# Optimization experiments

Measured on AMD Instinct MI355X. Metric: run time of the kernel, lower is better.

Reference implementation:

```python
"""One inference step (prompt group + sample group, shared weights) of a 2-layer hybrid decoder trunk.

Layer 0 (even): HGRN2 gated linear recurrence heads || short gated-conv channel groups, one combined
input projection whose columns are partitioned among both mixers, outputs concatenated into one
output projection. Layer 1 (odd): Mamba-2 SSD mixer (grouped B/C, causal depthwise conv, SiLU gate).
Every layer: adaLN(c)-modulated pre-RMSNorm token mixer + adaLN(c)-modulated pre-RMSNorm
squared-ReLU MLP, plain residual adds; one final RMSNorm. No positional encoding (order is carried
by the recurrences and causal convolutions).

Inputs:
  x_prompt (BATCH, SEQ, D_MODEL), x_sample (DEC_BATCH, DEC_SEQ, D_MODEL)
  c_prompt (BATCH, D_MODEL), c_sample (DEC_BATCH, D_MODEL)
  state_hgrn      (N_A_LAYERS, DEC_BATCH, A_HEADS, A_DK, A_DV)
  state_shortconv (N_A_LAYERS, DEC_BATCH, SC_WIDTH-1, B_WIDTH)
  state_ssm       (N_C_LAYERS, DEC_BATCH, M_HEADS, M_HEADDIM, M_STATE)
  state_mconv     (N_C_LAYERS, DEC_BATCH, M_CONV-1, M_CONV_DIM)
  then weights.
Returns the tuple:
  (y_prompt (BATCH, SEQ, D_MODEL), y_sample (DEC_BATCH, DEC_SEQ, D_MODEL),
   hgrn_prompt (N_A_LAYERS, BATCH, A_HEADS, A_DK, A_DV), hgrn_sample (N_A_LAYERS, DEC_BATCH, ...),
   shortconv_prompt (N_A_LAYERS, BATCH, SC_WIDTH-1, B_WIDTH), shortconv_sample (N_A_LAYERS, DEC_BATCH, ...),
   ssm_prompt (N_C_LAYERS, BATCH, M_HEADS, M_HEADDIM, M_STATE), ssm_sample (N_C_LAYERS, DEC_BATCH, ...),
   mconv_prompt (N_C_LAYERS, BATCH, M_CONV-1, M_CONV_DIM), mconv_sample (N_C_LAYERS, DEC_BATCH, ...))
No mixer keeps a position-indexed cache, so PAST_LEN / PAGE_SIZE do not enter any shape and there
is no page_table.
"""
import jax, jax.numpy as jnp
from jax import lax
import numpy as np

D_MODEL = 1024
BATCH = 8
SEQ = 2048
DEPTH = 2
DEC_BATCH = 128
DEC_SEQ = 1

N_A_LAYERS = (DEPTH + 1) // 2
N_C_LAYERS = DEPTH // 2

A_HEADS = 4
A_DK = 128
A_DV = 128
A_KW = A_HEADS * A_DK
A_WIDTH = A_HEADS * A_DV
A_CHUNK = 32
B_WIDTH = D_MODEL - A_WIDTH
SC_WIDTH = 3
EVEN_SPLITS = (A_KW, 2 * A_KW, 2 * A_KW + A_WIDTH, 2 * A_KW + 2 * A_WIDTH,
               2 * A_KW + 2 * A_WIDTH + B_WIDTH, 2 * A_KW + 2 * A_WIDTH + 2 * B_WIDTH)
IN_EVEN = 2 * A_KW + 2 * A_WIDTH + 3 * B_WIDTH

M_INNER = 2 * D_MODEL
M_HEADDIM = 64
M_HEADS = M_INNER // M_HEADDIM
M_STATE = 128
M_GROUPS = 4
M_HPG = M_HEADS // M_GROUPS
M_CONV = 4
M_CHUNK = 64
M_GN = M_GROUPS * M_STATE
M_CONV_DIM = M_INNER + 2 * M_GN
IN_ODD = M_INNER + M_CONV_DIM + M_HEADS

D_FF = 4 * D_MODEL
EPS = 1e-6


def rmsnorm(x, g):
    xf = x.astype(jnp.float32)
    y = xf * lax.rsqrt(jnp.mean(xf * xf, axis=-1, keepdims=True) + EPS)
    return (y * g.astype(jnp.float32)).astype(x.dtype)


def causal_dwconv(u, buf, w):
    full = jnp.concatenate([buf.astype(u.dtype), u], axis=1)
    T = u.shape[1]
    W = w.shape[0]
    out = sum(full[:, k:k + T] * w[k] for k in range(W))
    return out, full[:, full.shape[1] - (W - 1):]


def gla_chunked(q, k, v, logf, chunk):
    Bn, T, H, K = q.shape
    V = v.shape[-1]
    n = T // chunk
    r = lambda a: a.reshape(Bn, n, chunk, H, a.shape[-1]).astype(jnp.float32)
    q, k, v, logf = r(q), r(k), r(v), r(logf)
    b = jnp.cumsum(logf, axis=2)
    b_last = b[:, :, -1:]
    qd = q * jnp.exp(b)
    kd = k * jnp.exp(-b)
    mask = jnp.tril(jnp.ones((chunk, chunk), bool))
    att = jnp.where(mask, jnp.einsum('bnihk,bnjhk->bnhij', qd, kd), 0.0)
    o_intra = jnp.einsum('bnhij,bnjhv->bnihv', att, v)
    dS = jnp.einsum('bnjhk,bnjhv->bnhkv', k * jnp.exp(b_last - b), v)
    decay = jnp.exp(b_last[:, :, 0])

    def step(S, inp):
        d, ds = inp
        return d[..., None] * S + ds, S

    S_fin, S_in = lax.scan(step, jnp.zeros((Bn, H, K, V), jnp.float32),
                           (jnp.moveaxis(decay, 1, 0), jnp.moveaxis(dS, 1, 0)))
    S_in = jnp.moveaxis(S_in, 0, 1)
    o_inter = jnp.einsum('bnihk,bnhkv->bnihv', qd, S_in)
    return (o_intra + o_inter).reshape(Bn, T, H, V), S_fin


def gla_recurrent(q, k, v, logf, S0):
    def step(S, inp):
        qt, kt, vt, lft = inp
        S = jnp.exp(lft)[..., None] * S + kt[..., None] * vt[..., None, :]
        return S, jnp.einsum('bhk,bhkv->bhv', qt, S)

    xs = tuple(jnp.moveaxis(a.astype(jnp.float32), 1, 0) for a in (q, k, v, logf))
    S, o = lax.scan(step, S0.astype(jnp.float32), xs)
    return jnp.moveaxis(o, 0, 1), S


def ssd_chunked(x, dt, A, Bm, Cm, chunk):
    Bn, T, G, R, P = x.shape
    N = Bm.shape[-1]
    n = T // chunk
    x = x.reshape(Bn, n, chunk, G, R, P)
    dt = dt.reshape(Bn, n, chunk, G, R)
    Bm = Bm.reshape(Bn, n, chunk, G, N)
    Cm = Cm.reshape(Bn, n, chunk, G, N)
    cs = jnp.cumsum(dt * A, axis=2)
    seg = cs[:, :, :, None] - cs[:, :, None, :]
    mask = jnp.tril(jnp.ones((chunk, chunk), bool))[:, :, None, None]
    decay_ij = jnp.exp(jnp.where(mask, seg, -jnp.inf))
    cb = jnp.einsum('bnigs,bnjgs->bnijg', Cm, Bm)
    wts = cb[..., None] * decay_ij * dt[:, :, None]
    y_diag = jnp.einsum('bnijgr,bnjgrp->bnigrp', wts, x)
    cs_last = cs[:, :, -1:]
    xw = x * (jnp.exp(cs_last - cs) * dt)[..., None]
    dS = jnp.einsum('bnjgs,bnjgrp->bngrps', Bm, xw)
    chunk_decay = jnp.exp(cs_last[:, :, 0])

    def step(S, inp):
        d, ds = inp
        return d[..., None, None] * S + ds, S

    S_fin, S_in = lax.scan(step, jnp.zeros((Bn, G, R, P, N), jnp.float32),
                           (jnp.moveaxis(chunk_decay, 1, 0), jnp.moveaxis(dS, 1, 0)))
    S_in = jnp.moveaxis(S_in, 0, 1)
    y_off = jnp.einsum('bnigs,bngrps->bnigrp', Cm, S_in) * jnp.exp(cs)[..., None]
    return (y_diag + y_off).reshape(Bn, T, G, R, P), S_fin


def ssd_recurrent(x, dt, A, Bm, Cm, S0):
    def step(S, inp):
        xt, dtt, Bt, Ct = inp
        S = (jnp.exp(dtt * A)[..., None, None] * S
             + (dtt[..., None] * xt)[..., None] * Bt[:, :, None, None, :])
        return S, jnp.einsum('bgs,bgrps->bgrp', Ct, S)

    xs = tuple(jnp.moveaxis(a, 1, 0) for a in (x, dt, Bm, Cm))
    S, y = lax.scan(step, S0, xs)
    return jnp.moveaxis(y, 0, 1), S


def even_mixer(h, sc_buf, hgrn_state, w_in, lb, gnorm_w, sc_w, w_out, prompt):
    Bn, T, _ = h.shape
    proj = h @ w_in
    q, fz, iv, go, bg, cg, hv = jnp.split(proj, EVEN_SPLITS, axis=-1)
    f = lb + (1.0 - lb) * jax.nn.sigmoid(fz.astype(jnp.float32))
    hs = lambda a, d: a.reshape(Bn, T, A_HEADS, d)
    qh = hs(q.astype(jnp.float32), A_DK)
    kh = hs(1.0 - f, A_DK)
    lf = hs(jnp.log(f), A_DK)
    vh = hs(iv.astype(jnp.float32), A_DV)
    if prompt:
        o, S = gla_chunked(qh, kh, vh, lf, A_CHUNK)
    else:
        o, S = gla_recurrent(qh, kh, vh, lf, hgrn_state)
    o = rmsnorm(o, gnorm_w) * jax.nn.silu(hs(go.astype(jnp.float32), A_DV))
    o_a = o.reshape(Bn, T, A_WIDTH).astype(h.dtype)
    if sc_buf is None:
        sc_buf = jnp.zeros((Bn, SC_WIDTH - 1, B_WIDTH), h.dtype)
    conv, new_sc = causal_dwconv(cg * hv, sc_buf, sc_w)
    o_b = bg * conv
    out = jnp.concatenate([o_a, o_b], axis=-1) @ w_out
    return out, S, new_sc


def mamba_mixer(h, conv_buf, ssm_state, w_in, conv_w, conv_b, dt_bias, a_log, d_skip, norm_w, w_out, prompt):
    Bn, T, _ = h.shape
    z, xbc, dt_raw = jnp.split(h @ w_in, (M_INNER, M_INNER + M_CONV_DIM), axis=-1)
    if conv_buf is None:
        conv_buf = jnp.zeros((Bn, M_CONV - 1, M_CONV_DIM), h.dtype)
    xbc, new_buf = causal_dwconv(xbc, conv_buf, conv_w)
    xbc = jax.nn.silu(xbc + conv_b)
    xs, Bm, Cm = jnp.split(xbc.astype(jnp.float32), (M_INNER, M_INNER + M_GN), axis=-1)
    xs = xs.reshape(Bn, T, M_GROUPS, M_HPG, M_HEADDIM)
    Bm = Bm.reshape(Bn, T, M_GROUPS, M_STATE)
    Cm = Cm.reshape(Bn, T, M_GROUPS, M_STATE)
    dt = jax.nn.softplus(dt_raw.astype(jnp.float32) + dt_bias.astype(jnp.float32))
    dt = dt.reshape(Bn, T, M_GROUPS, M_HPG)
    A = -jnp.exp(a_log.astype(jnp.float32)).reshape(M_GROUPS, M_HPG)
    if prompt:
        y, S = ssd_chunked(xs, dt, A, Bm, Cm, M_CHUNK)
    else:
        S0 = ssm_state.astype(jnp.float32).reshape(Bn, M_GROUPS, M_HPG, M_HEADDIM, M_STATE)
        y, S = ssd_recurrent(xs, dt, A, Bm, Cm, S0)
    y = y + d_skip.astype(jnp.float32).reshape(M_GROUPS, M_HPG)[..., None] * xs
    y = y.reshape(Bn, T, M_INNER) * jax.nn.silu(z.astype(jnp.float32))
    y = rmsnorm(y.reshape(Bn, T, M_GROUPS, M_INNER // M_GROUPS),
                norm_w.reshape(M_GROUPS, M_INNER // M_GROUPS)).reshape(Bn, T, M_INNER)
    out = y.astype(h.dtype) @ w_out
    return out, S.reshape(Bn, M_HEADS, M_HEADDIM, M_STATE), new_buf


def trunk(x, c, st_hgrn, st_sc, st_ssm, st_mconv, params, prompt):
    (ada_w, ada_b, norm_mix, norm_mlp, norm_final, w_in_even, hgrn_lb, hgrn_gnorm, sc_w, w_out_even,
     w_in_odd, mconv_w, mconv_b, dt_bias, a_log, d_skip, m_norm, w_out_odd, mlp_w1, mlp_w2) = params
    p_lb = jax.nn.softmax(hgrn_lb.astype(jnp.float32), axis=0)
    lbs = jnp.cumsum(p_lb, axis=0) - p_lb[0]
    hg_l, sc_l, ssm_l, mc_l = [], [], [], []
    for l in range(DEPTH):
        j = l // 2
        mod = jax.nn.silu(c) @ ada_w[l] + ada_b[l]
        sh1, s1, g1, sh2, s2, g2 = jnp.split(mod[:, None, :], 6, axis=-1)
        h = rmsnorm(x, norm_mix[l]) * (1.0 + s1) + sh1
        if l % 2 == 0:
            out, S, buf = even_mixer(h, None if prompt else st_sc[j], None if prompt else st_hgrn[j],
                                     w_in_even[j], lbs[j + 1], hgrn_gnorm[j], sc_w[j], w_out_even[j], prompt)
            hg_l.append(S.astype(x.dtype))
            sc_l.append(buf.astype(x.dtype))
        else:
            out, S, buf = mamba_mixer(h, None if prompt else st_mconv[j], None if prompt else st_ssm[j],
                                      w_in_odd[j], mconv_w[j], mconv_b[j], dt_bias[j], a_log[j], d_skip[j],
                                      m_norm[j], w_out_odd[j], prompt)
            ssm_l.append(S.astype(x.dtype))
            mc_l.append(buf.astype(x.dtype))
        x = x + g1 * out
        h = rmsnorm(x, norm_mlp[l]) * (1.0 + s2) + sh2
        x = x + g2 * (jnp.square(jax.nn.relu(h @ mlp_w1[l])) @ mlp_w2[l])
    y = rmsnorm(x, norm_final)
    return y, jnp.stack(hg_l), jnp.stack(sc_l), jnp.stack(ssm_l), jnp.stack(mc_l)


def setup_inputs(seed: int = 0) -> dict:
    key = jax.random.key(seed)
    ks = jax.random.split(key, 32)
    nrm = lambda k, shape, s: jax.random.normal(k, shape, jnp.float32) * s
    dt0 = jnp.exp(jax.random.uniform(ks[20], (N_C_LAYERS, M_HEADS), jnp.float32)
                  * (np.log(0.1) - np.log(0.001)) + np.log(0.001))
    return {
        'x_prompt': nrm(ks[0], (BATCH, SEQ, D_MODEL), 1.0),
        'x_sample': nrm(ks[1], (DEC_BATCH, DEC_SEQ, D_MODEL), 1.0),
        'c_prompt': nrm(ks[2], (BATCH, D_MODEL), 1.0),
        'c_sample': nrm(ks[3], (DEC_BATCH, D_MODEL), 1.0),
        'state_hgrn': nrm(ks[4], (N_A_LAYERS, DEC_BATCH, A_HEADS, A_DK, A_DV), 0.3),
        'state_shortconv': nrm(ks[5], (N_A_LAYERS, DEC_BATCH, SC_WIDTH - 1, B_WIDTH), 1.0),
        'state_ssm': nrm(ks[6], (N_C_LAYERS, DEC_BATCH, M_HEADS, M_HEADDIM, M_STATE), 0.3),
        'state_mconv': nrm(ks[7], (N_C_LAYERS, DEC_BATCH, M_CONV - 1, M_CONV_DIM), 1.0),
        'ada_w': nrm(ks[8], (DEPTH, D_MODEL, 6 * D_MODEL), 0.5 * D_MODEL ** -0.5),
        'ada_b': nrm(ks[9], (DEPTH, 6 * D_MODEL), 0.02),
        'norm_mix': 1.0 + nrm(ks[10], (DEPTH, D_MODEL), 0.02),
        'norm_mlp': 1.0 + nrm(ks[11], (DEPTH, D_MODEL), 0.02),
        'norm_final': 1.0 + nrm(ks[12], (D_MODEL,), 0.02),
        'w_in_even': nrm(ks[13], (N_A_LAYERS, D_MODEL, IN_EVEN), D_MODEL ** -0.5),
        'hgrn_lb': nrm(ks[14], (N_A_LAYERS + 1, A_KW), 0.1),
        'hgrn_gnorm': 1.0 + nrm(ks[15], (N_A_LAYERS, A_DV), 0.02),
        'sc_w': nrm(ks[16], (N_A_LAYERS, SC_WIDTH, B_WIDTH), SC_WIDTH ** -0.5),
        'w_out_even': nrm(ks[17], (N_A_LAYERS, D_MODEL, D_MODEL), D_MODEL ** -0.5),
        'w_in_odd': nrm(ks[18], (N_C_LAYERS, D_MODEL, IN_ODD), D_MODEL ** -0.5),
        'mconv_w': nrm(ks[19], (N_C_LAYERS, M_CONV, M_CONV_DIM), M_CONV ** -0.5),
        'mconv_b': nrm(ks[21], (N_C_LAYERS, M_CONV_DIM), 0.02),
        'dt_bias': dt0 + jnp.log(-jnp.expm1(-dt0)),
        'a_log': jnp.log(jax.random.uniform(ks[22], (N_C_LAYERS, M_HEADS), jnp.float32, 1.0, 16.0)),
        'd_skip': 1.0 + nrm(ks[23], (N_C_LAYERS, M_HEADS), 0.1),
        'm_norm': 1.0 + nrm(ks[24], (N_C_LAYERS, M_INNER), 0.02),
        'w_out_odd': nrm(ks[25], (N_C_LAYERS, M_INNER, D_MODEL), M_INNER ** -0.5),
        'mlp_w1': nrm(ks[26], (DEPTH, D_MODEL, D_FF), D_MODEL ** -0.5),
        'mlp_w2': nrm(ks[27], (DEPTH, D_FF, D_MODEL), D_FF ** -0.5),
    }


def reference(x_prompt, x_sample, c_prompt, c_sample, state_hgrn, state_shortconv, state_ssm, state_mconv,
              ada_w, ada_b, norm_mix, norm_mlp, norm_final, w_in_even, hgrn_lb, hgrn_gnorm, sc_w, w_out_even,
              w_in_odd, mconv_w, mconv_b, dt_bias, a_log, d_skip, m_norm, w_out_odd, mlp_w1, mlp_w2):
    params = (ada_w, ada_b, norm_mix, norm_mlp, norm_final, w_in_even, hgrn_lb, hgrn_gnorm, sc_w, w_out_even,
              w_in_odd, mconv_w, mconv_b, dt_bias, a_log, d_skip, m_norm, w_out_odd, mlp_w1, mlp_w2)
    y_prompt, hg_p, sc_p, ssm_p, mc_p = trunk(x_prompt, c_prompt, None, None, None, None, params, True)
    y_sample, hg_s, sc_s, ssm_s, mc_s = trunk(x_sample, c_sample, state_hgrn, state_shortconv,
                                              state_ssm, state_mconv, params, False)
    return (y_prompt, y_sample, hg_p, hg_s, sc_p, sc_s, ssm_p, ssm_s, mc_p, mc_s)
```

## Files before the change

kernel.hip:

```cpp
#include <hip/hip_runtime.h>
#include <cstdio>
#include <cstdint>
namespace pg8 {
#define PG8_LAS __attribute__((address_space(3)))
typedef unsigned short bf16_t;
typedef short bf16x8 __attribute__((ext_vector_type(8)));
typedef float f32x4 __attribute__((ext_vector_type(4)));
typedef unsigned u32x4 __attribute__((ext_vector_type(4)));
constexpr int BM = 256, BK = 64, HALF = 128, HTB = HALF * BK * 2  , STAGE_BYTES = 8 * HTB, NXCD = 8, WGM = 8;

__host__ __device__ __forceinline__ int lds_byte(int r, int c) { const int st = (r >> 4) * 2 + (c >> 5), rr = r & 15, cc = c & 31, ob = rr * 64 + cc * 2; return st * 1024 + (ob ^ (((ob >> 9) & 1) << 5)); }
__host__ __device__ __forceinline__ void stage_rc(int b, int& R, int& C) { const int st = b / 1024, sb = b % 1024, swz = sb ^ (((sb >> 9) & 1) << 5); R = (st >> 1) * 16 + swz / 64; C = (st & 1) * 32 + (swz % 64) / 2; }
__host__ __device__ __forceinline__ int perm32(int rho) { const int n = rho >> 4, i = rho & 15; return 8 * (i >> 2) + 4 * n + (i & 3); }

struct Unit { int pm, pn; };
struct Gemm { const bf16_t* A; const bf16_t* Bt; int M, N, K; };

struct StaticOrder {
    int nM, nN, nwg, G, c;
    __host__ __device__ void init(int M, int N, int G_, int c_) { nM = M / BM; nN = N / BM; nwg = nM * nN; G = G_; c = c_; }
    __host__ __device__ bool next(int i, Unit& u) const {
        const long L = (long)i * G + c; if (L >= nwg) return false;
        int wgid = (int)L; { const int q = nwg / NXCD, r = nwg % NXCD, xcd = wgid % NXCD, off = wgid / NXCD; wgid = (xcd < r ? xcd * (q + 1) : r * (q + 1) + (xcd - r) * q) + off; }
        const int nig = WGM * nN, gid = wgid / nig, fm = gid * WGM, gsz = (nM - fm) < WGM ? (nM - fm) : WGM;
        u.pm = fm + ((wgid % nig) % gsz); u.pn = (wgid % nig) / gsz; return true;
    }
    __device__ __forceinline__ void a_ready(const Unit&) const {}
    __device__ __forceinline__ void done(const Unit&) const {}
};

__device__ __forceinline__ unsigned cvt_pk_bf16(float lo, float hi) { unsigned r; asm volatile("v_cvt_pk_bf16_f32 %0, %1, %2" : "=v"(r) : "v"(lo), "v"(hi)); return r; }

constexpr int ROWS_P = 16384, ROWS_T = 16512;
__device__ __forceinline__ int mod_row(int row) { return row < ROWS_P ? (row >> 11) : (row - ROWS_P + 8); }

template <int ACT> struct EpiBf16 {
    static constexpr bool PERM = true, AFTER_DRAIN = false;
    bf16_t* O; int ldc; const float* rs; const float* cb; int ldcb;
    __device__ __forceinline__ void operator()(const f32x4 (&acc)[2][2][4][2], const Unit& u, int wr, int wc, int fr, int fq) const {
        const int row0 = u.pm * BM + wr * 64 + fr; const int col0 = u.pn * BM + wc * 32 + 8 * fq;
        const float* cbr = cb + (size_t)(u.pm >> 3) * ldcb + col0;
        f32x4 cv[2][2];
#pragma unroll
        for (int bj = 0; bj < 2; ++bj) { cv[bj][0] = *(const f32x4*)(cbr + bj * HALF); cv[bj][1] = *(const f32x4*)(cbr + bj * HALF + 4); }
#pragma unroll
        for (int ai = 0; ai < 2; ++ai)
#pragma unroll
            for (int m = 0; m < 4; ++m) { const int row = row0 + ai * HALF + m * 16; bf16_t* rowp = O + (size_t)row * ldc + col0;
                const float rstd = __builtin_amdgcn_rsqf(rs[row] * (1.0f / 1024.0f) + 1e-6f);
#pragma unroll
                for (int bj = 0; bj < 2; ++bj) { f32x4 v0 = acc[ai][bj][m][0] * rstd + cv[bj][0], v1 = acc[ai][bj][m][1] * rstd + cv[bj][1];
                    if (ACT == 1) {
#pragma unroll
                        for (int e = 0; e < 4; ++e) { const float a = fmaxf(v0[e], 0.f), b = fmaxf(v1[e], 0.f); v0[e] = a * a; v1[e] = b * b; } }
                    u32x4 w; w.x = cvt_pk_bf16(v0[0], v0[1]); w.y = cvt_pk_bf16(v0[2], v0[3]); w.z = cvt_pk_bf16(v1[0], v1[1]); w.w = cvt_pk_bf16(v1[2], v1[3]);
                    *(u32x4*)(rowp + bj * HALF) = w; } }
    }
};

template <bool XIN_F32> struct EpiRes {
    static constexpr bool PERM = false, AFTER_DRAIN = false;
    const void* xin; bf16_t* out; const float* gate;
    bf16_t* xg; const float* gnw; const float* smod; float* rs_out;
    __device__ __forceinline__ void operator()(const f32x4 (&acc)[2][2][4][2], const Unit& u, int wr, int wc, int fr, int fq) const {
        typedef unsigned u32x2v __attribute__((ext_vector_type(2)));
        const int col0 = u.pn * BM + wc * 32 + 4 * fq; const int b = u.pm >> 3;
        const float* gr = gate + (size_t)b * 6144;
        f32x4 g4[2][2], gm[2][2];
#pragma unroll
        for (int bj = 0; bj < 2; ++bj)
#pragma unroll
            for (int n = 0; n < 2; ++n) { const int c = col0 + bj * HALF + n * 16; g4[bj][n] = *(const f32x4*)(gr + c);
                if (xg) gm[bj][n] = *(const f32x4*)(gnw + c) * (*(const f32x4*)(smod + (size_t)b * 6144 + c) + 1.0f); }
#pragma unroll
        for (int ai = 0; ai < 2; ++ai)
#pragma unroll
            for (int m = 0; m < 4; ++m) { const int row = u.pm * BM + ai * HALF + wr * 64 + m * 16 + fr; float ss = 0.f;
#pragma unroll
                for (int bj = 0; bj < 2; ++bj)
#pragma unroll
                    for (int n = 0; n < 2; ++n) { const int c = col0 + bj * HALF + n * 16; f32x4 x4;
                        if (XIN_F32) x4 = *(const f32x4*)((const float*)xin + (size_t)row * 1024 + c);
                        else { const u32x2v xb = *(const u32x2v*)((const bf16_t*)xin + (size_t)row * 1024 + c);
                            x4 = (f32x4){__builtin_bit_cast(float, xb.x << 16), __builtin_bit_cast(float, xb.x & 0xffff0000u), __builtin_bit_cast(float, xb.y << 16), __builtin_bit_cast(float, xb.y & 0xffff0000u)}; }
                        const f32x4 o4 = x4 + g4[bj][n] * acc[ai][bj][m][n];
                        u32x2v ow; ow.x = cvt_pk_bf16(o4[0], o4[1]); ow.y = cvt_pk_bf16(o4[2], o4[3]); *(u32x2v*)(out + (size_t)row * 1024 + c) = ow;
                        if (xg) { ss += (o4[0] * o4[0] + o4[1] * o4[1]) + (o4[2] * o4[2] + o4[3] * o4[3]); const f32x4 y = o4 * gm[bj][n];
                            u32x2v w; w.x = cvt_pk_bf16(y[0], y[1]); w.y = cvt_pk_bf16(y[2], y[3]); *(u32x2v*)(xg + (size_t)row * 1024 + c) = w; } }
                if (xg) { ss += __shfl_xor(ss, 16); ss += __shfl_xor(ss, 32); if (fq == 0) (void)__hip_atomic_fetch_add(rs_out + row, ss, __ATOMIC_RELAXED, __HIP_MEMORY_SCOPE_AGENT); } }
    }
};

template <class Epi, class Sched, bool ALIGN_EPI = false, bool SP2 = false>
__device__ __forceinline__ void gemm_phase(PG8_LAS unsigned char* lds, const Gemm g, const Sched& S, const Epi& E) {
    const int tid = threadIdx.x, wid = __builtin_amdgcn_readfirstlane(tid >> 6), lane = tid & 63, wr = wid >> 2, wc = wid & 3, fr = lane & 15, fq = lane >> 4;
    const int K = g.K, nt = K / BK;
    unsigned voffA[2], voffB[2];
#pragma unroll
    for (int i = 0; i < 2; ++i) { int R, C; stage_rc(tid * 16 + i * 8192, R, C); const int Rb = Epi::PERM ? ((R & ~31) + perm32(R & 31)) : R;
        voffA[i] = (unsigned)(R * K + C) * 2u; voffB[i] = (unsigned)(Rb * K + C) * 2u; }
    const size_t kstep = (size_t)(BK * 2);
    const size_t hstep = (size_t)HALF * K * 2;
    const size_t tstep = 2 * hstep;
    const unsigned ldsw = (unsigned)wid * 1024u;
    const int aoff = lds_byte(wr * 64 + fr, fq * 8), boff = lds_byte(wc * 32 + fr, fq * 8);
#define PG8_SA(b, h) (((b) * 2 + (h)) * HTB)
#define PG8_SB(b, h) ((4 + (b) * 2 + (h)) * HTB)
#define PG8_STAGE(bufoff, gbase, voff) do { _Pragma("unroll") for (int _i = 0; _i < 2; ++_i) \
        __builtin_amdgcn_global_load_lds((const unsigned*)((const char*)(gbase) + (voff)[_i]), (PG8_LAS unsigned*)(lds + (bufoff) + ldsw + _i * 8192), 16, 0, 0); } while (0)
#define PG8_LDA(dst, b, h) do { _Pragma("unroll") for (int m = 0; m < 4; ++m) _Pragma("unroll") for (int k = 0; k < 2; ++k) dst[m][k] = *(const PG8_LAS bf16x8*)(lds + PG8_SA(b, h) + aoff + m * 2048 + k * 1024); } while (0)
#define PG8_LDB(dst, b, h) do { _Pragma("unroll") for (int n = 0; n < 2; ++n) _Pragma("unroll") for (int k = 0; k < 2; ++k) dst[n][k] = *(const PG8_LAS bf16x8*)(lds + PG8_SB(b, h) + boff + n * 2048 + k * 1024); } while (0)
#define PG8_MMA(ai, bj, At, Bt) do { __builtin_amdgcn_s_setprio(1); _Pragma("unroll") for (int m = 0; m < 4; ++m) _Pragma("unroll") for (int n = 0; n < 2; ++n) _Pragma("unroll") for (int k = 0; k < 2; ++k) \
        acc[ai][bj][m][n] = __builtin_amdgcn_mfma_f32_16x16x32_bf16(Bt[n][k], At[m][k], acc[ai][bj][m][n], 0, 0, 0); __builtin_amdgcn_s_setprio(0); } while (0)
#define PG8_WAIT_V(n) asm volatile("s_waitcnt vmcnt(" #n ")" ::: "memory")
#define PG8_WAIT_L(n) asm volatile("s_waitcnt lgkmcnt(" #n ")" ::: "memory")
#define PG8_BAR __builtin_amdgcn_s_barrier()
#define PG8_SCHED __builtin_amdgcn_sched_barrier(0)
    Unit cur, nxt; int ui = 0;
    if (!S.next(0, cur)) return;
    f32x4 acc[2][2][4][2];
#pragma unroll
    for (int a = 0; a < 2; ++a)
#pragma unroll
        for (int b = 0; b < 2; ++b)
#pragma unroll
            for (int m = 0; m < 4; ++m)
#pragma unroll
                for (int n = 0; n < 2; ++n) acc[a][b][m][n] = (f32x4){0.f, 0.f, 0.f, 0.f};
    bf16x8 At[4][2], B0[2][2], B1[2][2];
    const char* cA = (const char*)g.A + (size_t)cur.pm * tstep; const char* cB = (const char*)g.Bt + (size_t)cur.pn * tstep;
    S.a_ready(cur);
    if constexpr (SP2) {
        PG8_STAGE(PG8_SB(0, 0), cB, voffB); PG8_STAGE(PG8_SB(0, 1), cB + hstep, voffB); PG8_STAGE(PG8_SA(0, 0), cA, voffA); PG8_STAGE(PG8_SA(0, 1), cA + hstep, voffA);
        if (wr == 1) PG8_BAR;
        PG8_WAIT_V(2); PG8_BAR;
        PG8_STAGE(PG8_SB(1, 0), cB + kstep, voffB); PG8_STAGE(PG8_SA(1, 0), cA + kstep, voffA); PG8_STAGE(PG8_SB(1, 1), cB + hstep + kstep, voffB);
        PG8_WAIT_V(6); PG8_BAR;
    } else {
        PG8_STAGE(PG8_SB(0, 0), cB, voffB); PG8_STAGE(PG8_SA(0, 0), cA, voffA); PG8_STAGE(PG8_SB(0, 1), cB + hstep, voffB); PG8_STAGE(PG8_SA(0, 1), cA + hstep, voffA);
        if (wr == 1) PG8_BAR;
        PG8_WAIT_V(4); PG8_BAR;
        PG8_STAGE(PG8_SB(1, 0), cB + kstep, voffB); PG8_STAGE(PG8_SA(1, 0), cA + kstep, voffA); PG8_STAGE(PG8_SB(1, 1), cB + hstep + kstep, voffB);
        PG8_WAIT_V(6); PG8_BAR;
    }
    for (;;) {
        const bool has_next = S.next(ui + 1, nxt);
        const char* nA = has_next ? (const char*)g.A + (size_t)nxt.pm * tstep : cA; const char* nB = has_next ? (const char*)g.Bt + (size_t)nxt.pn * tstep : cB;
        for (int t = 0; t < nt; t += 2) {
            const bool last = (t == nt - 2);
            const char* a1 = cA + (size_t)(t + 1) * kstep;
            const char* a2 = last ? nA : cA + (size_t)(t + 2) * kstep; const char* b2 = last ? nB : cB + (size_t)(t + 2) * kstep;
            const char* a3 = a2 + kstep; const char* b3 = b2 + kstep;
            if (last && has_next) S.a_ready(nxt);
            if constexpr (SP2) {
            PG8_LDB(B0, 0, 0); PG8_LDB(B1, 0, 1); PG8_SCHED; PG8_LDA(At, 0, 0); PG8_STAGE(PG8_SA(1, 1), a1 + hstep, voffA);
            PG8_WAIT_V(8); PG8_WAIT_L(0); PG8_BAR; PG8_MMA(0, 0, At, B0); PG8_MMA(0, 1, At, B1); PG8_BAR; PG8_SCHED;
            PG8_LDA(At, 0, 1); PG8_STAGE(PG8_SB(0, 0), b2, voffB); PG8_STAGE(PG8_SB(0, 1), b2 + hstep, voffB); PG8_STAGE(PG8_SA(0, 0), a2, voffA);
            PG8_WAIT_V(8); PG8_WAIT_L(0); PG8_BAR; PG8_MMA(1, 0, At, B0); PG8_MMA(1, 1, At, B1); PG8_BAR; PG8_SCHED;
            PG8_LDB(B0, 1, 0); PG8_LDB(B1, 1, 1); PG8_SCHED; PG8_LDA(At, 1, 0); PG8_STAGE(PG8_SA(0, 1), a2 + hstep, voffA);
            PG8_WAIT_V(8); PG8_WAIT_L(0); PG8_BAR; PG8_MMA(0, 0, At, B0); PG8_MMA(0, 1, At, B1); PG8_BAR; PG8_SCHED;
            PG8_LDA(At, 1, 1); PG8_STAGE(PG8_SB(1, 0), b3, voffB); PG8_STAGE(PG8_SB(1, 1), b3 + hstep, voffB); PG8_STAGE(PG8_SA(1, 0), a3, voffA);
            PG8_WAIT_V(8); PG8_WAIT_L(0); PG8_BAR; PG8_MMA(1, 0, At, B0); PG8_MMA(1, 1, At, B1); PG8_BAR; PG8_SCHED;
            } else {
            PG8_LDB(B0, 0, 0); PG8_SCHED; PG8_LDA(At, 0, 0); PG8_STAGE(PG8_SA(1, 1), a1 + hstep, voffA);
            PG8_WAIT_L(8); PG8_BAR; PG8_WAIT_L(0); PG8_MMA(0, 0, At, B0); PG8_BAR; PG8_SCHED;
            PG8_LDB(B1, 0, 1); PG8_STAGE(PG8_SB(0, 0), b2, voffB);
            PG8_BAR; PG8_WAIT_L(0); PG8_MMA(0, 1, At, B1); PG8_BAR;
            PG8_LDA(At, 0, 1); PG8_STAGE(PG8_SA(0, 0), a2, voffA);
            PG8_BAR; PG8_WAIT_L(0); PG8_MMA(1, 0, At, B0); PG8_BAR; PG8_SCHED;
            PG8_STAGE(PG8_SB(0, 1), b2 + hstep, voffB);
            PG8_WAIT_V(6); PG8_BAR; PG8_MMA(1, 1, At, B1); PG8_BAR;
            PG8_LDB(B0, 1, 0); PG8_SCHED; PG8_LDA(At, 1, 0); PG8_STAGE(PG8_SA(0, 1), a2 + hstep, voffA);
            PG8_WAIT_L(8); PG8_BAR; PG8_WAIT_L(0); PG8_MMA(0, 0, At, B0); PG8_BAR; PG8_SCHED;
            PG8_LDB(B1, 1, 1); PG8_STAGE(PG8_SB(1, 0), b3, voffB);
            PG8_BAR; PG8_WAIT_L(0); PG8_MMA(0, 1, At, B1); PG8_BAR;
            PG8_LDA(At, 1, 1); PG8_STAGE(PG8_SA(1, 0), a3, voffA);
            PG8_BAR; PG8_WAIT_L(0); PG8_MMA(1, 0, At, B0); PG8_BAR; PG8_SCHED;
            PG8_STAGE(PG8_SB(1, 1), b3 + hstep, voffB);
            PG8_WAIT_V(6); PG8_BAR; PG8_MMA(1, 1, At, B1); PG8_BAR;
            }
        }
        if constexpr (ALIGN_EPI) { if (wr == 0) PG8_BAR; }
        if constexpr (!Epi::AFTER_DRAIN) { E(acc, cur, wr, wc, fr, fq); S.done(cur); }
        if (!has_next) break;
#pragma unroll
        for (int a = 0; a < 2; ++a)
#pragma unroll
            for (int b = 0; b < 2; ++b)
#pragma unroll
                for (int m = 0; m < 4; ++m)
#pragma unroll
                    for (int n = 0; n < 2; ++n) acc[a][b][m][n] = (f32x4){0.f, 0.f, 0.f, 0.f};
        cur = nxt; cA = nA; cB = nB; ++ui;
        if constexpr (ALIGN_EPI) { if (wr == 1) PG8_BAR; }
    }
    PG8_WAIT_V(0);
    if constexpr (!ALIGN_EPI) { if (wr == 0) PG8_BAR; }
    PG8_BAR;
    if constexpr (Epi::AFTER_DRAIN) { E.fused(acc, cur, wr, wc, fr, fq, lds, wid, lane); S.done(cur); }
#undef PG8_SA
#undef PG8_SB
#undef PG8_STAGE
#undef PG8_LDA
#undef PG8_LDB
#undef PG8_MMA
#undef PG8_WAIT_V
#undef PG8_WAIT_L
#undef PG8_BAR
#undef PG8_SCHED
}
}

#ifndef PG8_SP2
#define PG8_SP2 true
#endif
#ifndef PG8_ALIGN
#define PG8_ALIGN true
#endif
#ifndef REP_MASK
#define REP_MASK 0
#endif
#ifndef REP2
#define REP2 0
#endif
#ifndef MEMFIRST
#define MEMFIRST 1
#endif
#ifndef SAMPLEFIRST
#define SAMPLEFIRST 1
#endif
#ifndef MK_ONE_LAUNCH
#define MK_ONE_LAUNCH 1
#endif

constexpr int NWAVES = 8, NTHR = 512;
constexpr int D = 1024, ROWS_P = 16384, ROWS_S = 128, ROWS_T = 16512, M_PAD = 16640, SEQ = 2048, NB = 8;
constexpr int IN_E = 3584, IN_O = 5152, IN_O_PAD = 5376, FF = 4096, MI = 2048, CONVD = 3072;
constexpr int NMODROW = 136, MODW = 6144;
constexpr float EPS = 1e-6f;
static_assert(ROWS_P == pg8::ROWS_P && ROWS_T == pg8::ROWS_T, "row constants");

constexpr size_t MiB = 1u << 20;
constexpr size_t WS_CTL = 0, CTL_ZERO_BYTES = 64 * 1024;
constexpr size_t WS_MOD = 1 * MiB;
constexpr size_t WS_WIE = 8 * MiB, WS_WOE = 15 * MiB, WS_WIO = 17 * MiB, WS_WOO = 28 * MiB, WS_W1 = 32 * MiB, WS_W2 = 48 * MiB;
constexpr size_t WS_XR = 64 * MiB;
constexpr size_t WS_H = 129 * MiB;
constexpr size_t WS_A2 = 162 * MiB;
constexpr size_t WS_Y1 = 129 * MiB;
constexpr size_t WS_BIG = 195 * MiB;
constexpr size_t WS_XBC = 366 * MiB;
constexpr size_t WS_SS = 464 * MiB;
constexpr size_t WS_DTB = 473 * MiB, WS_CSB = 476 * MiB;
constexpr size_t WS_RS = 480 * MiB;
constexpr size_t WS_SHB = 481 * MiB;
constexpr size_t WS_CB = 483 * MiB;
constexpr int CB_LD = 17152, CB_OFF0 = 0, CB_OFF1 = 3584, CB_OFF2 = 7680, CB_OFF3 = 13056;
constexpr size_t WS_H3 = WS_XBC;
constexpr size_t WS_END = 488 * MiB;
constexpr size_t WS_QB = WS_H, WS_OL = WS_H + 16 * MiB, WS_SSEG = WS_XBC, WS_DSEG = WS_XBC + 16 * MiB;
static_assert(WS_H + (size_t)M_PAD * D * 2 <= WS_A2 && WS_A2 + (size_t)M_PAD * D * 2 <= WS_BIG && WS_Y1 + (size_t)M_PAD * MI * 2 <= WS_BIG, "ws map 1");
static_assert(WS_BIG + (size_t)M_PAD * IN_O_PAD * 2 <= WS_XBC && WS_XBC + (size_t)M_PAD * CONVD * 2 <= WS_SS && WS_SS + (size_t)M_PAD * 128 * 4 <= WS_DTB && WS_DTB + (size_t)M_PAD * 32 * 4 <= WS_CSB && WS_CSB + (size_t)M_PAD * 32 * 4 <= WS_RS && WS_RS + (size_t)4 * M_PAD * 4 <= WS_SHB && WS_SHB + (size_t)4 * 192 * 1024 * 2 <= WS_CB && WS_CB + (size_t)64 * CB_LD * 4 <= WS_END, "ws map 2");
static_assert(WS_XR + (size_t)M_PAD * D * 4 <= WS_H && WS_WIO + (size_t)IN_O_PAD * D * 2 <= WS_WOO, "ws map 3");
constexpr int CW_BAR = 4096;

constexpr size_t O_Y = 0, O_HGP = 16908288, O_HGS = 17432576, O_SCP = 25821184, O_SCS = 25829376, O_SSMP = 25960448, O_SSMS = 28057600, O_MCP = 61612032, O_MCS = 61685760, O_END = 62865408;

constexpr int RING_BYTES = 131072, LDSCTL_OFF = RING_BYTES, MISC_OFF = LDSCTL_OFF + 320, YT_OFF = 133120, LDS_BYTES = 155648;

#define GAS __attribute__((address_space(1)))
#define LAS __attribute__((address_space(3)))
typedef unsigned short bf16;
typedef unsigned v4u __attribute__((ext_vector_type(4)));
typedef unsigned v2u __attribute__((ext_vector_type(2)));
typedef float f32x4 __attribute__((ext_vector_type(4)));
typedef float f32x16 __attribute__((ext_vector_type(16)));
typedef short bf16x8 __attribute__((ext_vector_type(8)));
typedef GAS unsigned gu32;
#define RLX_AGENT __ATOMIC_RELAXED, __HIP_MEMORY_SCOPE_AGENT
#define LDS_WAIT() asm volatile("s_waitcnt lgkmcnt(0)" ::: "memory")
#define VM_WAIT() asm volatile("s_waitcnt vmcnt(0)" ::: "memory")
typedef __bf16 bfv2 __attribute__((ext_vector_type(2)));
typedef float f32x2 __attribute__((ext_vector_type(2)));
__device__ __forceinline__ unsigned pk2(float lo, float hi) { const f32x2 v = {lo, hi}; return __builtin_bit_cast(unsigned, __builtin_convertvector(v, bfv2)); }
__device__ __forceinline__ unsigned f2bf(float f) { return pk2(f, 0.f) & 0xffffu; }
__device__ __forceinline__ float bf2f(unsigned h) { return __builtin_bit_cast(float, h << 16); }
__device__ __forceinline__ float bflo(unsigned w) { return __builtin_bit_cast(float, w << 16); }
__device__ __forceinline__ float bfhi(unsigned w) { return __builtin_bit_cast(float, w & 0xffff0000u); }
__device__ __forceinline__ float fexp_(float x) { return __builtin_amdgcn_exp2f(1.4426950408889634f * x); }
__device__ __forceinline__ float flog_(float x) { return 0.6931471805599453f * __builtin_amdgcn_logf(x); }
__device__ __forceinline__ float sigmoidf_(float x) { return __builtin_amdgcn_rcpf(1.f + __builtin_amdgcn_exp2f(-1.4426950408889634f * x)); }
__device__ __forceinline__ float siluf_(float x) { return x * sigmoidf_(x); }
__device__ __forceinline__ float softplusf_(float x) { return x > 15.f ? x : flog_(1.f + fexp_(x)); }
__device__ __forceinline__ float frsq_(float x) { return __builtin_amdgcn_rsqf(x); }
__device__ __forceinline__ float wave_sum(float v) {
#pragma unroll
    for (int o = 1; o < 64; o <<= 1) v += __shfl_xor(v, o);
    return v;
}

#define XB_TMO      128
#define XB_XCNT(j)  (256  + 64 * (j))
#define XB_XSUB(j)  (1280 + 64 * (j))
#define XB_XGEN(j)  (2304 + 64 * (j))
#define XB_TOP      3328
#define XB_TOPGEN   3392
#define XCD_BAR_WORDS 3456
#define XB_SPIN_CAP (1u << 18)

__device__ __forceinline__ unsigned xb_ld(unsigned* p)              { return __hip_atomic_load(p, __ATOMIC_RELAXED, __HIP_MEMORY_SCOPE_AGENT); }
__device__ __forceinline__ unsigned xb_add(unsigned* p, unsigned v) { return __hip_atomic_fetch_add(p, v, __ATOMIC_RELAXED, __HIP_MEMORY_SCOPE_AGENT); }
__device__ __forceinline__ unsigned xb_xcc_id() { return (unsigned)__builtin_amdgcn_s_getreg((3 << 11) | 20) & 0xFu; }
#define XB_SPIN(cond, bar) do { unsigned _sp = 0; while (cond) { __builtin_amdgcn_s_sleep(1); \
    if ((++_sp & 255u) == 0u) { if (xb_ld(&(bar)[XB_TMO])) break; if (_sp > XB_SPIN_CAP) { atomicAdd(&(bar)[XB_TMO], 1u); break; } } } } while (0)

struct XcdBarrier {
    unsigned* bar; unsigned x;
    volatile LAS unsigned* st;
};

__device__ __forceinline__ XcdBarrier xcd_barrier_post(unsigned* bar, volatile LAS unsigned* st) {
    XcdBarrier b; b.bar = bar; b.x = xb_xcc_id(); b.st = st;
    if (threadIdx.x == 0) (void)xb_add(&bar[XB_XCNT(b.x)], 1u);
    return b;
}
__device__ __forceinline__ void xcd_barrier_complete(unsigned* bar, unsigned x, unsigned& nloc, unsigned& nx) {
    const unsigned G = gridDim.x * gridDim.y * gridDim.z;
    unsigned sum, cnt, mine, sp = 0u;
    for (;;) {
        sum = 0u; cnt = 0u; mine = 0u;
#pragma unroll
        for (unsigned j = 0; j < 16; ++j) { const unsigned c = xb_ld(&bar[XB_XCNT(j)]); sum += c; cnt += (c > 0u) ? 1u : 0u; mine = (j == x) ? c : mine; }
        if (sum == G) break;
        __builtin_amdgcn_s_sleep(1);
        if ((++sp & 255u) == 0u) { if (xb_ld(&bar[XB_TMO])) break; if (sp > XB_SPIN_CAP) { atomicAdd(&bar[XB_TMO], 1u); break; } }
    }
    nloc = mine > 0u ? mine : 1u; nx = cnt > 0u ? cnt : 1u;
}

__device__ __forceinline__ void xcd_barrier(const XcdBarrier& b) {
    asm volatile("s_waitcnt vmcnt(0)" ::: "memory");
    __syncthreads();
    if (threadIdx.x == 0) {
        unsigned* bar = b.bar;
        __builtin_amdgcn_s_waitcnt(0);
        unsigned nloc = b.st[0], nx = b.st[1];
        if (nloc == 0u) { xcd_barrier_complete(bar, b.x, nloc, nx); b.st[0] = nloc; b.st[1] = nx; }
        const unsigned old = xb_add(&bar[XB_XSUB(b.x)], 1u);
        const unsigned gen = old / nloc;
        if (old + 1u == (gen + 1u) * nloc) {
            __builtin_amdgcn_fence(__ATOMIC_RELEASE, "agent");
            asm volatile("s_waitcnt vmcnt(0)" ::: "memory");
            const unsigned og = xb_add(&bar[XB_TOP], 1u);
            const unsigned tg = og / nx;
            if (og + 1u == (tg + 1u) * nx) xb_add(&bar[XB_TOPGEN], 1u);
            else XB_SPIN(xb_ld(&bar[XB_TOPGEN]) == tg, bar);
            __builtin_amdgcn_fence(__ATOMIC_ACQUIRE, "agent");
            xb_add(&bar[XB_XGEN(b.x)], 1u);
            asm volatile("s_waitcnt vmcnt(0)" ::: "memory");
        } else {
            XB_SPIN(xb_ld(&bar[XB_XGEN(b.x)]) == gen, bar);
            __builtin_amdgcn_fence(__ATOMIC_ACQUIRE, "agent");
            asm volatile("s_waitcnt vmcnt(0)" ::: "memory");
        }
    }
    __syncthreads();
}

struct Args { const float* in[28]; float* out; unsigned char* ws; int ph_lo, ph_hi; };
struct Ctx {
    LAS unsigned char* lds; int tid, lane, wave, G, vcu, bid;
    const float* const* in; float* out; unsigned char* ws;
};
enum { I_XP = 0, I_XS, I_CP, I_CS, I_SHG, I_SSC, I_SSSM, I_SMC, I_ADAW, I_ADAB, I_NMIX, I_NMLP, I_NFIN, I_WIE, I_HLB, I_HGN, I_SCW, I_WOE, I_WIO, I_MCW, I_MCB, I_DTB, I_ALOG, I_DSK, I_MNORM, I_WOO, I_W1, I_W2 };

__device__ __forceinline__ void p0_transpose_item(const float* W, int K, int N, bf16* WT, LAS float* scr, int item, int lane) {
    const int nblk = N / 32, kb = item / nblk, nb = item % nblk, k0 = 64 * kb, n0 = 32 * nb;
    f32x4 v[8];
#pragma unroll
    for (int i = 0; i < 8; ++i) v[i] = *(const GAS f32x4*)(W + (size_t)(k0 + 8 * i + (lane >> 3)) * N + n0 + 4 * (lane & 7));
#pragma unroll
    for (int i = 0; i < 8; ++i) { LAS float* d = scr + (8 * i + (lane >> 3)) * 33 + 4 * (lane & 7); d[0] = v[i].x; d[1] = v[i].y; d[2] = v[i].z; d[3] = v[i].w; }
    LDS_WAIT(); asm volatile("" ::: "memory");
    const int c = lane & 7;
#pragma unroll
    for (int j = 0; j < 4; ++j) { const int n = (lane >> 3) + 8 * j; const LAS float* s = scr + (8 * c) * 33 + n;
        v4u o; o.x = pk2(s[0 * 33], s[1 * 33]); o.y = pk2(s[2 * 33], s[3 * 33]); o.z = pk2(s[4 * 33], s[5 * 33]); o.w = pk2(s[6 * 33], s[7 * 33]);
        *(GAS v4u*)(WT + (size_t)(n0 + n) * K + k0 + 8 * c) = o; }
    LDS_WAIT(); asm volatile("" ::: "memory");
}
__device__ __forceinline__ bf16x8 pack8(const float (&v)[8]) { v4u o; o.x = pk2(v[0], v[1]); o.y = pk2(v[2], v[3]); o.z = pk2(v[4], v[5]); o.w = pk2(v[6], v[7]); return __builtin_bit_cast(bf16x8, o); }

__device__ __forceinline__ void p0_phase(const Ctx& F) {
    float* mod = (float*)(F.ws + WS_MOD);
    for (int task = F.bid; task < 384; task += F.G) {
        const int l = task / 192, n0 = (task % 192) * 32;
        const float* W = F.in[I_ADAW] + (size_t)l * 1024 * 6144;
        f32x16 acc[5];
#pragma unroll
        for (int rt = 0; rt < 5; ++rt)
#pragma unroll
            for (int e = 0; e < 16; ++e) acc[rt][e] = 0.f;
        const int r = F.lane & 31, h = F.lane >> 5;
        float wn[8];
#pragma unroll
        for (int j = 0; j < 8; ++j) wn[j] = W[(size_t)(F.wave * 128 + 8 * h + j) * 6144 + n0 + r];
        for (int ks = 0; ks < 8; ++ks) {
            const int kb = F.wave * 128 + ks * 16 + 8 * h;
            const bf16x8 bfrag = pack8(wn);
            if (ks + 1 < 8) {
#pragma unroll
                for (int j = 0; j < 8; ++j) wn[j] = W[(size_t)(kb + 16 + j) * 6144 + n0 + r]; }
#pragma unroll
            for (int rt = 0; rt < 5; ++rt) {
                const int row = rt * 32 + r; float cv[8];
                if (row < NMODROW) {
                    const float* cp = row < 8 ? F.in[I_CP] + (size_t)row * 1024 : F.in[I_CS] + (size_t)(row - 8) * 1024;
                    const f32x4 a = *(const f32x4*)(cp + kb), b = *(const f32x4*)(cp + kb + 4);
#pragma unroll
                    for (int e = 0; e < 4; ++e) { cv[e] = siluf_(a[e]); cv[4 + e] = siluf_(b[e]); }
                } else {
#pragma unroll
                    for (int e = 0; e < 8; ++e) cv[e] = 0.f;
                }
                acc[rt] = __builtin_amdgcn_mfma_f32_32x32x16_bf16(pack8(cv), bfrag, acc[rt], 0, 0, 0);
            }
        }
        LAS float* red = (LAS float*)F.lds;
#pragma unroll
        for (int rt = 0; rt < 5; ++rt) {
#pragma unroll
            for (int e = 0; e < 16; ++e) red[(F.wave * 16 + e) * 64 + F.lane] = acc[rt][e];
            __syncthreads();
            for (int s = F.tid; s < 1024; s += NTHR) {
                float sum = 0.f;
#pragma unroll
                for (int w = 0; w < 8; ++w) sum += red[w * 1024 + s];
                const int reg = s >> 6, ln = s & 63; const int row = rt * 32 + (reg & 3) + 8 * (reg >> 2) + 4 * (ln >> 5); const int n = n0 + (ln & 31);
                if (row < NMODROW) { const float val = sum + F.in[I_ADAB][l * MODW + n]; mod[((size_t)l * NMODROW + row) * MODW + n] = val;
                    const int chunk = n >> 10; if (chunk == 0 || chunk == 3) ((bf16*)(F.ws + WS_SHB))[((size_t)(l * 2 + (chunk == 3)) * 192 + row) * 1024 + (n & 1023)] = (bf16)f2bf(val); }
            }
            __syncthreads();
        }
    }
    __syncthreads();
    LAS float* scr = (LAS float*)(F.lds + F.wave * 16384);
    const int gw = F.vcu * NWAVES + F.wave, NGW = F.G * NWAVES;
    constexpr int I0 = 16 * 112, I1 = 16 * 32, I2 = 16 * 161, I3 = 32 * 32, I4 = 16 * 128, I5 = 64 * 32;
    constexpr int NITEMS = I0 + I1 + I2 + I3 + 2 * I4 + 2 * I5;
    const bool split = (F.G == 256); constexpr int NPASS1 = 5 * 2048;
    for (int pass = 0; pass < 2; ++pass) {
    int it0, istep, iend;
    if (!split) { if (pass) break; it0 = gw; istep = NGW; iend = NITEMS; }
    else if (pass == 0) { it0 = gw; istep = NGW; iend = NPASS1; }
    else { if (F.bid < 128) break; it0 = NPASS1 + (F.bid - 128) * NWAVES + F.wave; istep = 128 * NWAVES; iend = NITEMS; }
    for (int it = it0; it < iend; it += istep) {
        int r = it;
        if (r < I0) { p0_transpose_item(F.in[I_WIE], 1024, IN_E, (bf16*)(F.ws + WS_WIE), scr, r, F.lane); continue; } r -= I0;
        if (r < I1) { p0_transpose_item(F.in[I_WOE], 1024, 1024, (bf16*)(F.ws + WS_WOE), scr, r, F.lane); continue; } r -= I1;
        if (r < I2) { p0_transpose_item(F.in[I_WIO], 1024, IN_O, (bf16*)(F.ws + WS_WIO), scr, r, F.lane); continue; } r -= I2;
        if (r < I3) { p0_transpose_item(F.in[I_WOO], 2048, 1024, (bf16*)(F.ws + WS_WOO), scr, r, F.lane); continue; } r -= I3;
        if (r < 2 * I4) { const int l = r / I4; p0_transpose_item(F.in[I_W1] + (size_t)l * 1024 * FF, 1024, FF, (bf16*)(F.ws + WS_W1 + l * 8 * MiB), scr, r % I4, F.lane); continue; } r -= 2 * I4;
        { const int l = r / I5; p0_transpose_item(F.in[I_W2] + (size_t)l * FF * 1024, FF, 1024, (bf16*)(F.ws + WS_W2 + l * 8 * MiB), scr, r % I5, F.lane); }
    }
    }
    { GAS v4u* z = (GAS v4u*)(F.ws + WS_RS); const int n16 = 4 * M_PAD * 4 / 16;
      for (int i = F.bid * NTHR + F.tid; i < n16; i += F.G * NTHR) z[i] = (v4u){0u, 0u, 0u, 0u}; }
    { GAS v4u* z = (GAS v4u*)(F.ws + WS_WIO + (size_t)IN_O * 1024 * 2); const int n16 = (IN_O_PAD - IN_O) * 1024 * 2 / 16;
      for (int i = F.bid * NTHR + F.tid; i < n16; i += F.G * NTHR) z[i] = (v4u){0u, 0u, 0u, 0u}; }
}

template <int NR> __device__ __forceinline__ void norm_rows(const Ctx& F, size_t hoff, int rowb, const float* xp, const float* xs, const f32x4 (&g4)[4], const float* mod_sh, const float* mod_s) {
    bf16* H = (bf16*)(F.ws + hoff);
    f32x4 v[NR][4];
#pragma unroll
    for (int r = 0; r < NR; ++r) { const int row = rowb + r;
        if (row < ROWS_T) { const float* xr = row < ROWS_P ? xp + (size_t)row * D : xs + (size_t)(row - ROWS_P) * D; const GAS f32x4* x4 = (const GAS f32x4*)xr + F.lane;
#pragma unroll
            for (int j = 0; j < 4; ++j) v[r][j] = x4[64 * j]; }
        else {
#pragma unroll
            for (int j = 0; j < 4; ++j) v[r][j] = (f32x4){0.f, 0.f, 0.f, 0.f}; } }
#pragma unroll
    for (int r = 0; r < NR; ++r) { const int row = rowb + r;
        GAS v2u* o = (GAS v2u*)(H + (size_t)row * D) + F.lane;
        if (row >= ROWS_T) {
#pragma unroll
            for (int j = 0; j < 4; ++j) o[64 * j] = (v2u){0u, 0u};
            continue; }
        const int mr = pg8::mod_row(row); float ss = 0.f;
#pragma unroll
        for (int j = 0; j < 4; ++j) ss += (v[r][j].x * v[r][j].x + v[r][j].y * v[r][j].y) + (v[r][j].z * v[r][j].z + v[r][j].w * v[r][j].w);
        const float rstd = frsq_(wave_sum(ss) * (1.f / D) + EPS);
#pragma unroll
        for (int j = 0; j < 4; ++j) { const int c = 4 * (F.lane + 64 * j);
            const f32x4 s4 = *(const f32x4*)(mod_s + (size_t)mr * MODW + c), h4 = *(const f32x4*)(mod_sh + (size_t)mr * MODW + c);
            const f32x4 y = v[r][j] * rstd * g4[j] * (s4 + 1.f) + h4;
            o[64 * j] = (v2u){pk2(y.x, y.y), pk2(y.z, y.w)}; }
    }
}
__device__ __forceinline__ void norm_sample_phase(const Ctx& F, size_t hoff, const float* xs, const float* g, const float* mod_sh, const float* mod_s) {
    const int gw = F.vcu * NWAVES + F.wave, NGW = F.G * NWAVES;
    f32x4 g4[4];
#pragma unroll
    for (int j = 0; j < 4; ++j) g4[j] = *(const f32x4*)(g + 4 * (F.lane + 64 * j));
    for (int row = ROWS_P + gw; row < M_PAD; row += NGW) norm_rows<1>(F, hoff, row, xs, xs, g4, mod_sh, mod_s);
}
template <int NR> __device__ __forceinline__ void xg_rows(const Ctx& F, int rowb, const float* xp, const f32x4 (&g4)[4], const float* mod_s) {
    bf16* H = (bf16*)(F.ws + WS_H); float* RS = (float*)(F.ws + WS_RS);
    f32x4 v[NR][4];
#pragma unroll
    for (int r = 0; r < NR; ++r) { const GAS f32x4* x4 = (const GAS f32x4*)(xp + (size_t)(rowb + r) * D) + F.lane;
#pragma unroll
        for (int j = 0; j < 4; ++j) v[r][j] = x4[64 * j]; }
#pragma unroll
    for (int r = 0; r < NR; ++r) { const int row = rowb + r; GAS v2u* o = (GAS v2u*)(H + (size_t)row * D) + F.lane; float ss = 0.f;
#pragma unroll
        for (int j = 0; j < 4; ++j) ss += (v[r][j].x * v[r][j].x + v[r][j].y * v[r][j].y) + (v[r][j].z * v[r][j].z + v[r][j].w * v[r][j].w);
        ss = wave_sum(ss); if (F.lane == 0) RS[row] = ss;
        const int mr = row >> 11;
#pragma unroll
        for (int j = 0; j < 4; ++j) { const int c = 4 * (F.lane + 64 * j);
            const f32x4 s4 = *(const f32x4*)(mod_s + (size_t)mr * MODW + c);
            const f32x4 y = v[r][j] * g4[j] * (s4 + 1.f);
            o[64 * j] = (v2u){pk2(y.x, y.y), pk2(y.z, y.w)}; }
    }
}
__device__ __forceinline__ void xg_phase(const Ctx& F, const float* xp, const float* xs, const float* g, const float* mod_sh, const float* mod_s) {
    const int gw = F.vcu * NWAVES + F.wave, NGW = F.G * NWAVES;
    f32x4 g4[4];
#pragma unroll
    for (int j = 0; j < 4; ++j) g4[j] = *(const f32x4*)(g + 4 * (F.lane + 64 * j));
    for (int rowb = gw * 4; rowb < ROWS_P; rowb += NGW * 4) xg_rows<4>(F, rowb, xp, g4, mod_s);
    for (int row = ROWS_P + gw; row < M_PAD; row += NGW) norm_rows<1>(F, WS_H, row, xs, xs, g4, mod_sh, mod_s);
}
template <int NR, bool BF> __device__ __forceinline__ void final_rows(const Ctx& F, int rowb, const f32x4 (&g4)[4]) {
    const float* XR = (const float*)(F.ws + WS_XR); const bf16* XRb = (const bf16*)(F.ws + WS_XR);
    f32x4 v[NR][4];
#pragma unroll
    for (int r = 0; r < NR; ++r) {
        if (BF) { const GAS v2u* x2 = (const GAS v2u*)(XRb + (size_t)(rowb + r) * D) + F.lane;
#pragma unroll
            for (int j = 0; j < 4; ++j) { const v2u w = x2[64 * j]; v[r][j] = (f32x4){bflo(w.x), bfhi(w.x), bflo(w.y), bfhi(w.y)}; } }
        else { const GAS f32x4* x4 = (const GAS f32x4*)(XR + (size_t)(rowb + r) * D) + F.lane;
#pragma unroll
            for (int j = 0; j < 4; ++j) v[r][j] = x4[64 * j]; } }
#pragma unroll
    for (int r = 0; r < NR; ++r) { GAS f32x4* o = (GAS f32x4*)(F.out + O_Y + (size_t)(rowb + r) * D) + F.lane; float ss = 0.f;
#pragma unroll
        for (int j = 0; j < 4; ++j) ss += (v[r][j].x * v[r][j].x + v[r][j].y * v[r][j].y) + (v[r][j].z * v[r][j].z + v[r][j].w * v[r][j].w);
        const float rstd = frsq_(wave_sum(ss) * (1.f / D) + EPS);
#pragma unroll
        for (int j = 0; j < 4; ++j) o[64 * j] = v[r][j] * rstd * g4[j]; }
}
__device__ __forceinline__ void final_phase(const Ctx& F) {
    const float* g = F.in[I_NFIN];
    const int gw = F.vcu * NWAVES + F.wave, NGW = F.G * NWAVES;
    f32x4 g4[4];
#pragma unroll
    for (int j = 0; j < 4; ++j) g4[j] = *(const f32x4*)(g + 4 * (F.lane + 64 * j));
    for (int rowb = gw * 4; rowb < ROWS_P; rowb += NGW * 4) final_rows<4, true>(F, rowb, g4);
    for (int row = ROWS_P + gw; row < ROWS_T; row += NGW) final_rows<1, false>(F, row, g4);
}

__device__ __forceinline__ float hgrn_lb(const Ctx& F, int c) { const float* hl = F.in[I_HLB]; return sigmoidf_(hl[512 + c] - hl[c]); }

template <int CTRL> __device__ __forceinline__ float dppf(float x) { return __builtin_bit_cast(float, __builtin_amdgcn_update_dpp(0, __builtin_bit_cast(int, x), CTRL, 0xF, 0xF, false)); }
__device__ __forceinline__ float red16(float x) {
    x += dppf<0xB1>(x); x += dppf<0x4E>(x); x += dppf<0x124>(x); x += dppf<0x128>(x); return x;
}
__device__ __forceinline__ void unpack8(const v4u a, float (&f)[8]) {
#pragma unroll
    for (int e = 0; e < 4; ++e) { f[2 * e] = bflo(a[e]); f[2 * e + 1] = bfhi(a[e]); }
}
typedef short s16x4 __attribute__((ext_vector_type(4)));
__device__ __forceinline__ bf16x8 tr16_pair(LAS unsigned char* p0, LAS unsigned char* p1) {
    const s16x4 a = __builtin_amdgcn_ds_read_tr16_b64_v4i16((LAS s16x4*)p0), b = __builtin_amdgcn_ds_read_tr16_b64_v4i16((LAS s16x4*)p1);
    return __builtin_shufflevector(a, b, 0, 1, 2, 3, 4, 5, 6, 7);
}
__device__ __forceinline__ bf16x8 cat64(v2u a, v2u b) { return __builtin_bit_cast(bf16x8, (v4u){a.x, a.y, b.x, b.y}); }
__device__ __forceinline__ bf16x8 acc_pair_bf16(f32x4 a, f32x4 b) { return __builtin_bit_cast(bf16x8, (v4u){pk2(a[0], a[1]), pk2(a[2], a[3]), pk2(b[0], b[1]), pk2(b[2], b[3])}); }
#define MFMA16(a, b, c) __builtin_amdgcn_mfma_f32_16x16x32_bf16((a), (b), (c), 0, 0, 0)

__device__ __forceinline__ void mix0_gla_seg(const Ctx& F, int unit) {
    const int seg = unit & 7, h = (unit >> 3) & 3, b = unit >> 5;
    bf16* QB = (bf16*)(F.ws + WS_QB); bf16* OL = (bf16*)(F.ws + WS_OL); float* SSEG = (float*)(F.ws + WS_SSEG); float* DSEG = (float*)(F.ws + WS_DSEG);
    const bf16* PROJ = (const bf16*)(F.ws + WS_BIG);
    constexpr int RS1 = 272, RSA = 80;
    constexpr int OFF_QD = 0, OFF_KD = 8704, OFF_KT = 17408, OFF_V = 26112, OFF_ATT = 34816, OFF_LF = 37376, OFF_PS = 53760, OFF_DEC = 55808, OFF_SSQ = 56320, OFF_OT = 57344;
    LAS unsigned char* L = F.lds;
    LAS float* LF = (LAS float*)(L + OFF_LF); LAS float* PS = (LAS float*)(L + OFF_PS); LAS float* DEC = (LAS float*)(L + OFF_DEC); LAS float* SSQ = (LAS float*)(L + OFF_SSQ);
    const int tid = F.tid, lane = F.lane, w = F.wave, g = lane >> 4, r15 = lane & 15, qq = r15 >> 2, pp = lane & 3;
    const int j1 = tid >> 4, ko = tid & 15;
    const int k2 = tid & 127, part = tid >> 7;
    float lbv[8];
#pragma unroll
    for (int e = 0; e < 8; ++e) lbv[e] = hgrn_lb(F, h * 128 + 8 * ko + e);
    float bc[8];
#pragma unroll
    for (int e = 0; e < 8; ++e) bc[e] = 0.f;
    f32x4 st[8];
#pragma unroll
    for (int i = 0; i < 8; ++i) st[i] = (f32x4){0.f, 0.f, 0.f, 0.f};
    const bf16* prow = PROJ + (size_t)(b * SEQ + seg * 256 + j1) * IN_E + h * 128 + 8 * ko;
    v4u q8 = *(const GAS v4u*)prow, z8 = *(const GAS v4u*)(prow + 512), i8 = *(const GAS v4u*)(prow + 1024);
    for (int c = 0; c < 8; ++c) {
        const int row0 = b * SEQ + seg * 256 + c * 32;
        float qf[8], kf[8];
        { float lf[8];
#pragma unroll
          for (int e = 0; e < 4; ++e) {
              qf[2 * e] = bflo(q8[e]); qf[2 * e + 1] = bfhi(q8[e]);
              const float f0 = lbv[2 * e] + (1.f - lbv[2 * e]) * sigmoidf_(bflo(z8[e])), f1 = lbv[2 * e + 1] + (1.f - lbv[2 * e + 1]) * sigmoidf_(bfhi(z8[e]));
              kf[2 * e] = 1.f - f0; kf[2 * e + 1] = 1.f - f1; lf[2 * e] = __logf(f0); lf[2 * e + 1] = __logf(f1); }
          *(LAS f32x4*)&LF[j1 * 128 + 8 * ko] = (f32x4){lf[0], lf[1], lf[2], lf[3]}; *(LAS f32x4*)&LF[j1 * 128 + 8 * ko + 4] = (f32x4){lf[4], lf[5], lf[6], lf[7]};
          *(LAS v4u*)(L + OFF_V + j1 * RS1 + 16 * ko) = i8; }
        if (c + 1 < 8) { prow += (size_t)32 * IN_E; q8 = *(const GAS v4u*)prow; z8 = *(const GAS v4u*)(prow + 512); i8 = *(const GAS v4u*)(prow + 1024); }
        __syncthreads();
        { float x[8];
#pragma unroll
          for (int e = 0; e < 8; ++e) x[e] = LF[(8 * part + e) * 128 + k2];
#pragma unroll
          for (int e = 1; e < 8; ++e) x[e] += x[e - 1];
#pragma unroll
          for (int e = 0; e < 8; ++e) LF[(8 * part + e) * 128 + k2] = x[e];
          PS[part * 128 + k2] = x[7]; }
        __syncthreads();
        { const int pj = j1 >> 3;
          f32x4 o0 = (f32x4){0.f, 0.f, 0.f, 0.f}, o1 = o0, t0 = o0, t1 = o0;
#pragma unroll
          for (int p = 0; p < 3; ++p) { const f32x4 a = *(const LAS f32x4*)&PS[p * 128 + 8 * ko], bb = *(const LAS f32x4*)&PS[p * 128 + 8 * ko + 4];
              t0 += a; t1 += bb; if (p < pj) { o0 += a; o1 += bb; } }
          const f32x4 b0 = *(const LAS f32x4*)&LF[j1 * 128 + 8 * ko] + o0, b1 = *(const LAS f32x4*)&LF[j1 * 128 + 8 * ko + 4] + o1;
          const f32x4 l0 = *(const LAS f32x4*)&LF[31 * 128 + 8 * ko] + t0, l1 = *(const LAS f32x4*)&LF[31 * 128 + 8 * ko + 4] + t1;
          float qd[8], kd[8], kt[8];
#pragma unroll
          for (int e = 0; e < 8; ++e) { const float bv = e < 4 ? b0[e & 3] : b1[e & 3], lv = e < 4 ? l0[e & 3] : l1[e & 3];
              qd[e] = qf[e] * __expf(bv); kd[e] = kf[e] * __expf(-bv); kt[e] = kf[e] * __expf(lv - bv); }
          *(LAS v4u*)(L + OFF_QD + j1 * RS1 + 16 * ko) = (v4u){pk2(qd[0], qd[1]), pk2(qd[2], qd[3]), pk2(qd[4], qd[5]), pk2(qd[6], qd[7])};
          *(LAS v4u*)(L + OFF_KD + j1 * RS1 + 16 * ko) = (v4u){pk2(kd[0], kd[1]), pk2(kd[2], kd[3]), pk2(kd[4], kd[5]), pk2(kd[6], kd[7])};
          *(LAS v4u*)(L + OFF_KT + j1 * RS1 + 16 * ko) = (v4u){pk2(kt[0], kt[1]), pk2(kt[2], kt[3]), pk2(kt[4], kt[5]), pk2(kt[6], kt[7])};
          { float qb[8];
#pragma unroll
            for (int e = 0; e < 8; ++e) qb[e] = qd[e] * fexp_(bc[e]);
            *(GAS v4u*)(QB + (size_t)(row0 + j1) * 512 + h * 128 + 8 * ko) = (v4u){pk2(qb[0], qb[1]), pk2(qb[2], qb[3]), pk2(qb[4], qb[5]), pk2(qb[6], qb[7])};
#pragma unroll
            for (int e = 0; e < 8; ++e) bc[e] += (e < 4 ? l0[e & 3] : l1[e & 3]); }
          if (j1 == 0) { *(LAS f32x4*)&DEC[8 * ko] = (f32x4){__expf(l0[0]), __expf(l0[1]), __expf(l0[2]), __expf(l0[3])}; *(LAS f32x4*)&DEC[8 * ko + 4] = (f32x4){__expf(l1[0]), __expf(l1[1]), __expf(l1[2]), __expf(l1[3])}; } }
        __syncthreads();
        if (w < 4) {
            const int it = w >> 1, jt = w & 1; f32x4 a4 = (f32x4){0.f, 0.f, 0.f, 0.f};
            if (jt <= it) {
#pragma unroll
                for (int ks = 0; ks < 4; ++ks) {
                    const bf16x8 a = *(const LAS bf16x8*)(L + OFF_QD + (16 * it + r15) * RS1 + (32 * ks + 8 * g) * 2), bb = *(const LAS bf16x8*)(L + OFF_KD + (16 * jt + r15) * RS1 + (32 * ks + 8 * g) * 2);
                    a4 = MFMA16(a, bb, a4); } }
#pragma unroll
            for (int reg = 0; reg < 4; ++reg) { const int i = 16 * it + 4 * g + reg, j = 16 * jt + r15;
                *(LAS bf16*)(L + OFF_ATT + i * RSA + 2 * j) = (bf16)f2bf(j <= i ? a4[reg] : 0.f); }
        }
        f32x4 acc_o[2] = {(f32x4){0.f, 0.f, 0.f, 0.f}, (f32x4){0.f, 0.f, 0.f, 0.f}};
#pragma unroll
        for (int ks = 0; ks < 4; ++ks) {
            const bf16x8 bfrag = acc_pair_bf16(st[2 * ks], st[2 * ks + 1]);
#pragma unroll
            for (int it = 0; it < 2; ++it) {
                const v2u a0 = *(const LAS v2u*)(L + OFF_QD + (16 * it + r15) * RS1 + (32 * ks + 4 * g) * 2), a1 = *(const LAS v2u*)(L + OFF_QD + (16 * it + r15) * RS1 + (32 * ks + 16 + 4 * g) * 2);
                acc_o[it] = MFMA16(cat64(a0, a1), bfrag, acc_o[it]); } }
        __syncthreads();
        const bf16x8 vfrag = tr16_pair(L + OFF_V + (8 * g + qq) * RS1 + (16 * w + 4 * pp) * 2, L + OFF_V + (8 * g + 4 + qq) * RS1 + (16 * w + 4 * pp) * 2);
#pragma unroll
        for (int it = 0; it < 2; ++it) { const bf16x8 a = *(const LAS bf16x8*)(L + OFF_ATT + (16 * it + r15) * RSA + 16 * g); acc_o[it] = MFMA16(a, vfrag, acc_o[it]); }
#pragma unroll
        for (int kt8 = 0; kt8 < 8; ++kt8) {
            const bf16x8 a = tr16_pair(L + OFF_KT + (8 * g + qq) * RS1 + (16 * kt8 + 4 * pp) * 2, L + OFF_KT + (8 * g + 4 + qq) * RS1 + (16 * kt8 + 4 * pp) * 2);
            const f32x4 d4 = *(const LAS f32x4*)&DEC[16 * kt8 + 4 * g];
            st[kt8] = MFMA16(a, vfrag, st[kt8] * d4); }
#pragma unroll
        for (int it = 0; it < 2; ++it)
#pragma unroll
            for (int reg = 0; reg < 4; ++reg) *(LAS bf16*)(L + OFF_OT + (16 * it + 4 * g + reg) * RS1 + (16 * w + r15) * 2) = (bf16)f2bf(acc_o[it][reg]);
        __syncthreads();
        *(GAS v4u*)(OL + (size_t)(row0 + j1) * 512 + h * 128 + 8 * ko) = *(const LAS v4u*)(L + OFF_OT + j1 * RS1 + 16 * ko);
    }
    if (j1 == 0) { *(GAS f32x4*)(DSEG + unit * 128 + 8 * ko) = (f32x4){fexp_(bc[0]), fexp_(bc[1]), fexp_(bc[2]), fexp_(bc[3])}; *(GAS f32x4*)(DSEG + unit * 128 + 8 * ko + 4) = (f32x4){fexp_(bc[4]), fexp_(bc[5]), fexp_(bc[6]), fexp_(bc[7])}; }
#pragma unroll
    for (int kt8 = 0; kt8 < 8; ++kt8) *(GAS f32x4*)(SSEG + (size_t)unit * 16384 + ((w * 8 + kt8) * 64 + lane) * 4) = st[kt8];
    __syncthreads();
}

__device__ __forceinline__ void mix0_gla_fix(const Ctx& F, int unit) {
    const int seg = unit & 7, h = (unit >> 3) & 3, b = unit >> 5;
    const bf16* PROJ = (const bf16*)(F.ws + WS_BIG); bf16* A2 = (bf16*)(F.ws + WS_A2);
    const bf16* QB = (const bf16*)(F.ws + WS_QB); const bf16* OL = (const bf16*)(F.ws + WS_OL); const float* SSEG = (const float*)(F.ws + WS_SSEG); const float* DSEG = (const float*)(F.ws + WS_DSEG);
    constexpr int RS1 = 272, RSO = 528; constexpr int OFF_QD = 0, OFF_O32 = 8704;
    LAS unsigned char* L = F.lds;
    const int tid = F.tid, lane = F.lane, w = F.wave, g = lane >> 4, r15 = lane & 15;
    const int j1 = tid >> 4, ko = tid & 15;
    float gn8[8];
#pragma unroll
    for (int e = 0; e < 8; ++e) gn8[e] = F.in[I_HGN][8 * ko + e];
    const size_t rowj = (size_t)(b * SEQ + seg * 256 + j1);
    const bf16* qrow = QB + rowj * 512 + h * 128 + 8 * ko; const bf16* orow = OL + rowj * 512 + h * 128 + 8 * ko; const bf16* grow = PROJ + rowj * IN_E + 1536 + h * 128 + 8 * ko;
    v4u q8 = *(const GAS v4u*)qrow, o8 = *(const GAS v4u*)orow, g8 = *(const GAS v4u*)grow;
    f32x4 st[8];
#pragma unroll
    for (int i = 0; i < 8; ++i) st[i] = (f32x4){0.f, 0.f, 0.f, 0.f};
    for (int sp = 0; sp < seg; ++sp) {
        const float* ss = SSEG + (size_t)(unit - seg + sp) * 16384 + (size_t)(w * 8 * 64 + lane) * 4; const float* dd = DSEG + (unit - seg + sp) * 128;
        f32x4 sv[8];
#pragma unroll
        for (int kt8 = 0; kt8 < 8; ++kt8) sv[kt8] = *(const GAS f32x4*)(ss + kt8 * 256);
#pragma unroll
        for (int kt8 = 0; kt8 < 8; ++kt8) { const f32x4 d4 = *(const f32x4*)(dd + 16 * kt8 + 4 * g); st[kt8] = st[kt8] * d4 + sv[kt8]; }
    }
    if (seg == 7) {
        float* hgp = F.out + O_HGP + (size_t)((b * 4 + h) * 128) * 128;
        const float* ss = SSEG + (size_t)unit * 16384 + (size_t)(w * 8 * 64 + lane) * 4; const float* dd = DSEG + unit * 128;
#pragma unroll
        for (int kt8 = 0; kt8 < 8; ++kt8) { const f32x4 d4 = *(const f32x4*)(dd + 16 * kt8 + 4 * g); const f32x4 fin = st[kt8] * d4 + *(const GAS f32x4*)(ss + kt8 * 256);
#pragma unroll
            for (int reg = 0; reg < 4; ++reg) hgp[(size_t)(16 * kt8 + 4 * g + reg) * 128 + 16 * w + r15] = fin[reg]; }
    }
    bf16x8 bfr[4];
#pragma unroll
    for (int ks = 0; ks < 4; ++ks) bfr[ks] = acc_pair_bf16(st[2 * ks], st[2 * ks + 1]);
    for (int c = 0; c < 8; ++c) {
        const size_t row = rowj + (size_t)c * 32;
        *(LAS v4u*)(L + OFF_QD + j1 * RS1 + 16 * ko) = q8;
        const v4u oc = o8, gc = g8;
        if (c + 1 < 8) { qrow += (size_t)32 * 512; orow += (size_t)32 * 512; grow += (size_t)32 * IN_E; q8 = *(const GAS v4u*)qrow; o8 = *(const GAS v4u*)orow; g8 = *(const GAS v4u*)grow; }
        __syncthreads();
        f32x4 acc_o[2] = {(f32x4){0.f, 0.f, 0.f, 0.f}, (f32x4){0.f, 0.f, 0.f, 0.f}};
#pragma unroll
        for (int ks = 0; ks < 4; ++ks)
#pragma unroll
            for (int it = 0; it < 2; ++it) {
                const v2u a0 = *(const LAS v2u*)(L + OFF_QD + (16 * it + r15) * RS1 + (32 * ks + 4 * g) * 2), a1 = *(const LAS v2u*)(L + OFF_QD + (16 * it + r15) * RS1 + (32 * ks + 16 + 4 * g) * 2);
                acc_o[it] = MFMA16(cat64(a0, a1), bfr[ks], acc_o[it]); }
#pragma unroll
        for (int it = 0; it < 2; ++it)
#pragma unroll
            for (int reg = 0; reg < 4; ++reg) *(LAS float*)(L + OFF_O32 + (16 * it + 4 * g + reg) * RSO + (16 * w + r15) * 4) = acc_o[it][reg];
        __syncthreads();
        { const f32x4 c0 = *(const LAS f32x4*)(L + OFF_O32 + j1 * RSO + 32 * ko), c1 = *(const LAS f32x4*)(L + OFF_O32 + j1 * RSO + 32 * ko + 16);
          float o[8], gt[8];
          unpack8(oc, o); unpack8(gc, gt);
#pragma unroll
          for (int e = 0; e < 4; ++e) { o[e] += c0[e]; o[4 + e] += c1[e]; }
          float ss = 0.f;
#pragma unroll
          for (int e = 0; e < 8; ++e) ss += o[e] * o[e];
          const float rstd = frsq_(red16(ss) * (1.f / 128.f) + EPS);
          float y[8];
#pragma unroll
          for (int e = 0; e < 8; ++e) y[e] = o[e] * rstd * gn8[e] * siluf_(gt[e]);
          *(GAS v4u*)(A2 + row * D + h * 128 + 8 * ko) = (v4u){pk2(y[0], y[1]), pk2(y[2], y[3]), pk2(y[4], y[5]), pk2(y[6], y[7])}; }
    }
    __syncthreads();
}

__device__ __forceinline__ void mix0_gla_sample(const Ctx& F, int bs, int h) {
    const bf16* PROJ = (const bf16*)(F.ws + WS_BIG); bf16* A2 = (bf16*)(F.ws + WS_A2);
    LAS float* qs = (LAS float*)F.lds; LAS float* fs = qs + 128; LAS float* ssum = qs + 256; LAS float* red = qs + 512;
    const int v4 = F.tid & 31, kq = F.tid >> 5, row = ROWS_P + bs;
    const bf16* pr = PROJ + (size_t)row * IN_E + h * 128;
    const size_t base = (size_t)((bs * 4 + h) * 128) * 128;
    const float* s0p = F.in[I_SHG] + base + (size_t)(8 * kq) * 128 + 4 * v4; float* s1p = F.out + O_HGS + base + (size_t)(8 * kq) * 128 + 4 * v4;
    f32x4 s0[8];
#pragma unroll
    for (int kk = 0; kk < 8; ++kk) s0[kk] = *(const f32x4*)(s0p + (size_t)kk * 128);
    if (F.tid < 128) { const float lb = hgrn_lb(F, h * 128 + F.tid); qs[F.tid] = bf2f(pr[F.tid]); fs[F.tid] = lb + (1.f - lb) * sigmoidf_(bf2f(pr[512 + F.tid])); }
    const v2u iv = *(const GAS v2u*)(pr + 1024 + 4 * v4);
    const f32x4 vt = (f32x4){bflo(iv.x), bfhi(iv.x), bflo(iv.y), bfhi(iv.y)};
    __syncthreads();
    f32x4 po = (f32x4){0.f, 0.f, 0.f, 0.f};
#pragma unroll
    for (int kk = 0; kk < 8; ++kk) { const float f = fs[8 * kq + kk], q = qs[8 * kq + kk]; const f32x4 s = s0[kk] * f + vt * (1.f - f); *(f32x4*)(s1p + (size_t)kk * 128) = s; po += s * q; }
    *(LAS f32x4*)&red[kq * 128 + 4 * v4] = po;
    __syncthreads();
    float o = 0.f;
    if (F.tid < 128) {
#pragma unroll
        for (int q = 0; q < 16; ++q) o += red[q * 128 + F.tid];
        const float sw = wave_sum(o * o); if (F.lane == 0) ssum[F.wave] = sw; }
    __syncthreads();
    if (h == 0) {
        const int c = F.tid; const bf16* prs = PROJ + (size_t)row * IN_E; const float* wsc = F.in[I_SCW]; const float* stp = F.in[I_SSC] + (size_t)bs * 1024;
        const float bg = bf2f(prs[2048 + c]), u0 = bf2f(prs[2560 + c]) * bf2f(prs[3072 + c]), u2 = stp[c], u1 = stp[512 + c];
        F.out[O_SCS + (size_t)bs * 1024 + c] = u1; F.out[O_SCS + (size_t)bs * 1024 + 512 + c] = u0;
        A2[(size_t)row * D + 512 + c] = (bf16)f2bf(bg * (wsc[c] * u2 + wsc[512 + c] * u1 + wsc[1024 + c] * u0));
    }
    if (F.tid < 128) { const float rstd = frsq_((ssum[0] + ssum[1]) * (1.f / 128.f) + EPS); const float g = bf2f(pr[1536 + F.tid]);
        A2[(size_t)row * D + h * 128 + F.tid] = (bf16)f2bf(o * rstd * F.in[I_HGN][F.tid] * siluf_(g)); }
    __syncthreads();
}

__device__ __forceinline__ void mix0_sc(const Ctx& F, int unit) {
    const bf16* PROJ = (const bf16*)(F.ws + WS_BIG); bf16* A2 = (bf16*)(F.ws + WS_A2);
    const int o = F.tid & 63, rg = F.tid >> 6, c0 = 8 * o;
    const float* wp = F.in[I_SCW];
    float w0[8], w1[8], w2[8];
#pragma unroll
    for (int e = 0; e < 8; ++e) { w0[e] = wp[c0 + e]; w1[e] = wp[512 + c0 + e]; w2[e] = wp[1024 + c0 + e]; }
    float u1[8], u2[8];
    const int rowb = unit * 64 + 8 * rg;
    const bool prompt = unit < 256;
    if (prompt) {
        const int t = rowb & (SEQ - 1);
        float a[8], b[8];
        if (t >= 1) { unpack8(*(const GAS v4u*)(PROJ + (size_t)(rowb - 1) * IN_E + 2560 + c0), a); unpack8(*(const GAS v4u*)(PROJ + (size_t)(rowb - 1) * IN_E + 3072 + c0), b);
#pragma unroll
            for (int e = 0; e < 8; ++e) u1[e] = a[e] * b[e]; }
        else {
#pragma unroll
            for (int e = 0; e < 8; ++e) u1[e] = 0.f; }
        if (t >= 2) { unpack8(*(const GAS v4u*)(PROJ + (size_t)(rowb - 2) * IN_E + 2560 + c0), a); unpack8(*(const GAS v4u*)(PROJ + (size_t)(rowb - 2) * IN_E + 3072 + c0), b);
#pragma unroll
            for (int e = 0; e < 8; ++e) u2[e] = a[e] * b[e]; }
        else {
#pragma unroll
            for (int e = 0; e < 8; ++e) u2[e] = 0.f; }
    }
#pragma unroll 2
    for (int r = 0; r < 8; ++r) {
        const int row = rowb + r;
        const bf16* pr = PROJ + (size_t)row * IN_E;
        float bg[8], cg[8], hv[8], u0[8];
        unpack8(*(const GAS v4u*)(pr + 2048 + c0), bg); unpack8(*(const GAS v4u*)(pr + 2560 + c0), cg); unpack8(*(const GAS v4u*)(pr + 3072 + c0), hv);
#pragma unroll
        for (int e = 0; e < 8; ++e) u0[e] = cg[e] * hv[e];
        if (!prompt) { const int bs = row - ROWS_P; const float* stp = F.in[I_SSC] + (size_t)bs * 1024 + c0;
            const f32x4 a0 = *(const f32x4*)stp, a1 = *(const f32x4*)(stp + 4), b0 = *(const f32x4*)(stp + 512), b1 = *(const f32x4*)(stp + 516);
#pragma unroll
            for (int e = 0; e < 4; ++e) { u2[e] = a0[e]; u2[4 + e] = a1[e]; u1[e] = b0[e]; u1[4 + e] = b1[e]; }
            float* so = F.out + O_SCS + (size_t)bs * 1024 + c0;
            *(f32x4*)so = b0; *(f32x4*)(so + 4) = b1; *(f32x4*)(so + 512) = (f32x4){u0[0], u0[1], u0[2], u0[3]}; *(f32x4*)(so + 516) = (f32x4){u0[4], u0[5], u0[6], u0[7]};
        } else if ((row & (SEQ - 1)) == SEQ - 1) { float* so = F.out + O_SCP + (size_t)(row >> 11) * 1024 + c0;
            *(f32x4*)so = (f32x4){u1[0], u1[1], u1[2], u1[3]}; *(f32x4*)(so + 4) = (f32x4){u1[4], u1[5], u1[6], u1[7]};
            *(f32x4*)(so + 512) = (f32x4){u0[0], u0[1], u0[2], u0[3]}; *(f32x4*)(so + 516) = (f32x4){u0[4], u0[5], u0[6], u0[7]}; }
        float y[8];
#pragma unroll
        for (int e = 0; e < 8; ++e) y[e] = bg[e] * (w0[e] * u2[e] + w1[e] * u1[e] + w2[e] * u0[e]);
        *(GAS v4u*)(A2 + (size_t)row * D + 512 + c0) = (v4u){pk2(y[0], y[1]), pk2(y[2], y[3]), pk2(y[4], y[5]), pk2(y[6], y[7])};
#pragma unroll
        for (int e = 0; e < 8; ++e) { u2[e] = u1[e]; u1[e] = u0[e]; }
    }
}
__device__ __forceinline__ void mix0_phaseA(const Ctx& F) {
    constexpr int NG = 256, NU1 = 512, NU2 = ROWS_P / 64;
    const bool mem_first = (MEMFIRST == 2) ? ((F.bid & 1) != 0) : (MEMFIRST == 1);
    for (int pass = 0; pass < 2; ++pass) {
        if ((pass == 0) == mem_first) {
            for (int rep = 0; rep < ((REP2 & 2) ? 2 : 1); ++rep)
            for (int u = F.bid; u < NU1 + NU2; u += F.G) {
                if (u < NU2) mix0_sc(F, u);
                else mix0_gla_sample(F, (u - NU2) >> 2, (u - NU2) & 3);
            }
        } else {
            for (int rep = 0; rep < ((REP2 & 1) ? 2 : 1); ++rep)
            for (int u = F.bid; u < NG; u += F.G) mix0_gla_seg(F, u);
        }
    }
}
__device__ __forceinline__ void mix0_phaseB(const Ctx& F) { for (int rep = 0; rep < ((REP2 & 16) ? 2 : 1); ++rep) for (int u = F.bid; u < 256; u += F.G) mix0_gla_fix(F, u); }

__device__ __forceinline__ void conv1_phase(const Ctx& F) {
    const bf16* PROJ = (const bf16*)(F.ws + WS_BIG); bf16* XBC = (bf16*)(F.ws + WS_XBC);
    float* DTB = (float*)(F.ws + WS_DTB); float* CSB = (float*)(F.ws + WS_CSB);
    if (F.tid >= 416) return;
    if (F.tid >= 384) {
        const int hd = F.tid - 384; const float A = -fexp_(F.in[I_ALOG][hd]), dtb = F.in[I_DTB][hd];
        for (int unit = F.vcu; unit < ROWS_T / 64; unit += F.G) {
            const int row0 = unit * 64; float run = 0.f;
            for (int r8 = 0; r8 < 64; r8 += 8) {
                unsigned short raw[8];
#pragma unroll
                for (int e = 0; e < 8; ++e) raw[e] = PROJ[(size_t)(row0 + r8 + e) * IN_O_PAD + 5120 + hd];
#pragma unroll
                for (int e = 0; e < 8; ++e) { const float dt = softplusf_(bf2f(raw[e]) + dtb); run += dt * A; DTB[(size_t)(row0 + r8 + e) * 32 + hd] = dt; CSB[(size_t)(row0 + r8 + e) * 32 + hd] = run; }
            }
        }
        return;
    }
    const int c0 = 8 * F.tid;
    const float* wp = F.in[I_MCW];
    float w0[8], w1[8], w2[8], w3[8], bs8[8];
#pragma unroll
    for (int e = 0; e < 8; ++e) { w0[e] = wp[c0 + e]; w1[e] = wp[CONVD + c0 + e]; w2[e] = wp[2 * CONVD + c0 + e]; w3[e] = wp[3 * CONVD + c0 + e]; bs8[e] = F.in[I_MCB][c0 + e]; }
    for (int unit = F.vcu; unit < ROWS_P / 16; unit += F.G) {
        const int row0 = unit * 16; const bool head = (row0 & (SEQ - 1)) == 0;
        v4u raw[19];
#pragma unroll
        for (int e = 0; e < 19; ++e) raw[e] = (e < 3 && head) ? (v4u){0u, 0u, 0u, 0u} : *(const GAS v4u*)(PROJ + (size_t)(row0 - 3 + e) * IN_O_PAD + 2048 + c0);
        float u1[8], u2[8], u3[8];
        unpack8(raw[0], u3); unpack8(raw[1], u2); unpack8(raw[2], u1);
#pragma unroll
        for (int rr = 0; rr < 16; ++rr) {
            const int row = row0 + rr; float u0[8];
            unpack8(raw[3 + rr], u0);
            if (rr == 15 && (row & (SEQ - 1)) == SEQ - 1) {
                float* so = F.out + O_MCP + (size_t)(row >> 11) * 3 * CONVD + c0;
#pragma unroll
                for (int e = 0; e < 8; ++e) { so[e] = u2[e]; so[CONVD + e] = u1[e]; so[2 * CONVD + e] = u0[e]; } }
            float y[8];
#pragma unroll
            for (int e = 0; e < 8; ++e) y[e] = siluf_(w0[e] * u3[e] + w1[e] * u2[e] + w2[e] * u1[e] + w3[e] * u0[e] + bs8[e]);
            *(GAS v4u*)(XBC + (size_t)row * CONVD + c0) = (v4u){pk2(y[0], y[1]), pk2(y[2], y[3]), pk2(y[4], y[5]), pk2(y[6], y[7])};
#pragma unroll
            for (int e = 0; e < 8; ++e) { u3[e] = u2[e]; u2[e] = u1[e]; u1[e] = u0[e]; }
        }
    }
    for (int bsi = F.vcu; bsi < ROWS_S; bsi += F.G) {
        const int row = ROWS_P + bsi;
        if (F.tid < 32) *(GAS f32x4*)((float*)(F.ws + WS_SS) + (size_t)row * 128 + 4 * F.tid) = (f32x4){0.f, 0.f, 0.f, 0.f}; float u0[8], u1[8], u2[8], u3[8];
        unpack8(*(const GAS v4u*)(PROJ + (size_t)row * IN_O_PAD + 2048 + c0), u0);
        const float* stp = F.in[I_SMC] + (size_t)bsi * 3 * CONVD + c0;
#pragma unroll
        for (int e = 0; e < 8; ++e) { u3[e] = stp[e]; u2[e] = stp[CONVD + e]; u1[e] = stp[2 * CONVD + e]; }
        float* so = F.out + O_MCS + (size_t)bsi * 3 * CONVD + c0;
#pragma unroll
        for (int e = 0; e < 8; ++e) { so[e] = u2[e]; so[CONVD + e] = u1[e]; so[2 * CONVD + e] = u0[e]; }
        float y[8];
#pragma unroll
        for (int e = 0; e < 8; ++e) y[e] = siluf_(w0[e] * u3[e] + w1[e] * u2[e] + w2[e] * u1[e] + w3[e] * u0[e] + bs8[e]);
        *(GAS v4u*)(XBC + (size_t)row * CONVD + c0) = (v4u){pk2(y[0], y[1]), pk2(y[2], y[3]), pk2(y[4], y[5]), pk2(y[6], y[7])};
    }
}

__device__ __forceinline__ void mix1_ssd_sample(const Ctx& F, int bs, int hq, int lds_off = 0) {
    const bf16* PROJ = (const bf16*)(F.ws + WS_BIG); const bf16* XBC = (const bf16*)(F.ws + WS_XBC); bf16* Y1 = (bf16*)(F.ws + WS_Y1); float* SS = (float*)(F.ws + WS_SS);
    LAS float* yl = (LAS float*)(F.lds + lds_off);
    const int g = hq >> 1, p = F.tid >> 3, sq = F.tid & 7, row = ROWS_P + bs;
    const bf16* xb = XBC + (size_t)row * CONVD; const bf16* pr = PROJ + (size_t)row * IN_O_PAD;
    f32x4 s0[4][4];
#pragma unroll
    for (int hh = 0; hh < 4; ++hh) { const float* sp = F.in[I_SSSM] + ((size_t)(bs * 32 + 4 * hq + hh) * 64 + p) * 128 + sq * 16;
#pragma unroll
        for (int j4 = 0; j4 < 4; ++j4) s0[hh][j4] = *(const f32x4*)(sp + j4 * 4); }
    f32x4 Bv[4], Cv[4];
#pragma unroll
    for (int j4 = 0; j4 < 4; ++j4) { const v2u b4 = *(const GAS v2u*)(xb + 2048 + g * 128 + sq * 16 + j4 * 4), c4 = *(const GAS v2u*)(xb + 2560 + g * 128 + sq * 16 + j4 * 4);
        Bv[j4] = (f32x4){bflo(b4.x), bfhi(b4.x), bflo(b4.y), bfhi(b4.y)}; Cv[j4] = (f32x4){bflo(c4.x), bfhi(c4.x), bflo(c4.y), bfhi(c4.y)}; }
#pragma unroll
    for (int hh = 0; hh < 4; ++hh) {
        const int hd = 4 * hq + hh;
        const float A = -fexp_(F.in[I_ALOG][hd]), Dk = F.in[I_DSK][hd], dtb = F.in[I_DTB][hd];
        const float xv = bf2f(xb[hd * 64 + p]), dt = softplusf_(bf2f(pr[5120 + hd]) + dtb), dA = fexp_(dt * A), dtx = dt * xv;
        float* s1 = F.out + O_SSMS + ((size_t)(bs * 32 + hd) * 64 + p) * 128 + sq * 16;
        f32x4 ya = (f32x4){0.f, 0.f, 0.f, 0.f};
#pragma unroll
        for (int j4 = 0; j4 < 4; ++j4) { const f32x4 s = s0[hh][j4] * dA + Bv[j4] * dtx; *(f32x4*)(s1 + j4 * 4) = s; ya += Cv[j4] * s; }
        float y = (ya[0] + ya[1]) + (ya[2] + ya[3]);
        y += __shfl_xor(y, 1); y += __shfl_xor(y, 2); y += __shfl_xor(y, 4);
        const float yg = (y + Dk * xv) * siluf_(bf2f(pr[hd * 64 + p]));
        if (sq == 0) { Y1[(size_t)row * MI + hd * 64 + p] = (bf16)f2bf(yg); yl[hh * 64 + p] = yg * yg; }
    }
    __syncthreads();
    if (F.wave < 4) { const float ss = wave_sum(yl[F.wave * 64 + F.lane]); if (F.lane < 4) SS[(size_t)row * 128 + (4 * hq + F.wave) * 4 + F.lane] = F.lane == 0 ? ss : 0.f; }
    __syncthreads();
}

__device__ __forceinline__ unsigned ssd_tile(int idx) {
    const unsigned long long tab = (0ull) | (1ull << 6) | ((1ull | (1ull << 2)) << 12) | (2ull << 18) | ((2ull | (1ull << 2)) << 24) | ((2ull | (2ull << 2)) << 30) | (3ull << 36) | ((3ull | (1ull << 2)) << 42)
                                 | ((3ull | (2ull << 2)) << 48) | ((3ull | (3ull << 2)) << 54);
    if (idx < 10) return (unsigned)(tab >> (6 * idx)) & 63u;
    return idx == 10 ? (0u | (1u << 2) | 16u) : (2u | (3u << 2) | 16u);
}
__device__ __forceinline__ void mix1_ssd_prompt(const Ctx& F, int b, int hd, int su0 = -1, int sustep = 0) {
    const bf16* PROJ = (const bf16*)(F.ws + WS_BIG); const bf16* XBC = (const bf16*)(F.ws + WS_XBC); bf16* Y1 = (bf16*)(F.ws + WS_Y1); float* SS = (float*)(F.ws + WS_SS);
    const float* DTB = (const float*)(F.ws + WS_DTB); const float* CSB = (const float*)(F.ws + WS_CSB);
    constexpr int RSB = 272, RSX = 144, RSW = 144;
    constexpr int OFF_BR = 0, OFF_CR = 17408, OFF_X = 34816, OFF_XW = 44032, OFF_W = 53248, OFF_CS = 62464, OFF_DT = 62720, SET = 62976;
    static_assert(2 * SET <= RING_BYTES, "two image sets fit the LDS ring");
    LAS unsigned char* L0 = F.lds;
    const int tid = F.tid, lane = F.lane, w = F.wave, g = lane >> 4, r15 = lane & 15, qq = r15 >> 2, pp = lane & 3;
    const int ps = w & 3, ih = w >> 2, grp = hd >> 3;
    const float Dk = F.in[I_DSK][hd];
    f32x4 st[8];
#pragma unroll
    for (int i = 0; i < 8; ++i) st[i] = (f32x4){0.f, 0.f, 0.f, 0.f};
    const int jb = tid >> 4, ob = tid & 15, jx = tid >> 3, ox = tid & 7;
    const bf16* gB = XBC + (size_t)(b * SEQ + jb) * CONVD + 2048 + grp * 128 + 8 * ob;
    const bf16* gX = XBC + (size_t)(b * SEQ + jx) * CONVD + hd * 64 + 8 * ox;
    const float* gS = (tid < 64 ? CSB : DTB) + (size_t)(b * SEQ + (tid & 63)) * 32 + hd;
    v4u B0, B1, C0, C1, X0; float sv = 0.f;
#define SSD_LOAD() do { B0 = *(const GAS v4u*)gB; B1 = *(const GAS v4u*)(gB + (size_t)32 * CONVD); C0 = *(const GAS v4u*)(gB + 512); C1 = *(const GAS v4u*)(gB + 512 + (size_t)32 * CONVD); X0 = *(const GAS v4u*)gX; \
        if (tid < 128) sv = *gS; gB += (size_t)64 * CONVD; gX += (size_t)64 * CONVD; gS += 64 * 32; } while (0)
#define SSD_STAGE(Ls) do { *(LAS v4u*)((Ls) + OFF_BR + jb * RSB + 16 * ob) = B0; *(LAS v4u*)((Ls) + OFF_BR + (jb + 32) * RSB + 16 * ob) = B1; \
        *(LAS v4u*)((Ls) + OFF_CR + jb * RSB + 16 * ob) = C0; *(LAS v4u*)((Ls) + OFF_CR + (jb + 32) * RSB + 16 * ob) = C1; *(LAS v4u*)((Ls) + OFF_X + jx * RSX + 16 * ox) = X0; \
        if (tid < 128) *(LAS float*)((Ls) + (tid < 64 ? OFF_CS : OFF_DT) + 4 * (tid & 63)) = sv; } while (0)
#define SSD_P2(Ls) do { const LAS float* CSp = (const LAS float*)((Ls) + OFF_CS); const LAS float* DTp = (const LAS float*)((Ls) + OFF_DT); \
        { const float fac = fexp_(CSp[63] - CSp[jx]) * DTp[jx]; const v4u Xc = *(const LAS v4u*)((Ls) + OFF_X + jx * RSX + 16 * ox); \
          *(LAS v4u*)((Ls) + OFF_XW + jx * RSX + 16 * ox) = (v4u){pk2(bflo(Xc.x) * fac, bfhi(Xc.x) * fac), pk2(bflo(Xc.y) * fac, bfhi(Xc.y) * fac), pk2(bflo(Xc.z) * fac, bfhi(Xc.z) * fac), pk2(bflo(Xc.w) * fac, bfhi(Xc.w) * fac)}; } \
        _Pragma("unroll") for (int rep = 0; rep < 2; ++rep) { const int idx = w + 8 * rep; \
            if (idx < 12) { const unsigned tc = ssd_tile(idx); const int it = tc & 3, jt = (tc >> 2) & 3; const bool zero = (tc & 16u) != 0u; \
                f32x4 a4 = (f32x4){0.f, 0.f, 0.f, 0.f}; \
                if (!zero) { _Pragma("unroll") for (int ks = 0; ks < 4; ++ks) { \
                        const bf16x8 a = *(const LAS bf16x8*)((Ls) + OFF_BR + (16 * jt + r15) * RSB + (32 * ks + 8 * g) * 2), bb = *(const LAS bf16x8*)((Ls) + OFF_CR + (16 * it + r15) * RSB + (32 * ks + 8 * g) * 2); \
                        a4 = MFMA16(a, bb, a4); } } \
                const int i = 16 * it + r15; const float csi = CSp[i]; float wv[4]; \
                const f32x4 cj = *(const LAS f32x4*)&CSp[16 * jt + 4 * g], dj = *(const LAS f32x4*)&DTp[16 * jt + 4 * g]; \
                _Pragma("unroll") for (int reg = 0; reg < 4; ++reg) { const int j = 16 * jt + 4 * g + reg; wv[reg] = (!zero && j <= i) ? a4[reg] * fexp_(csi - cj[reg]) * dj[reg] : 0.f; } \
                *(LAS v2u*)((Ls) + OFF_W + i * RSW + (16 * jt + 4 * g) * 2) = (v2u){pk2(wv[0], wv[1]), pk2(wv[2], wv[3])}; } } } while (0)
    SSD_LOAD(); SSD_STAGE(L0); SSD_LOAD();
    __syncthreads();
    SSD_P2(L0); SSD_STAGE(L0 + SET); SSD_LOAD();
    __syncthreads();
    float smy = 0.f;
    v4u z8 = *(const GAS v4u*)(PROJ + (size_t)(b * SEQ + (tid >> 3)) * IN_O_PAD + hd * 64 + 8 * (tid & 7));
    for (int c = 0; c < 32; ++c) {
        const int row0 = b * SEQ + c * 64;
        LAS unsigned char* L = L0 + (c & 1) * SET; LAS unsigned char* Ln = L0 + ((c + 1) & 1) * SET;
        const LAS float* CS = (const LAS float*)(L + OFF_CS);
        const float csl = CS[63];
        f32x4 sm0, sm1; v2u smb0, smb1, smc0, smc1; size_t smoff = 0; int smrow = 0, smhd = 0;
        if (su0 >= 0) { const int job = c >> 1, su = su0 + (job >> 2) * sustep; smrow = ROWS_P + (su >> 3); smhd = 4 * (su & 7) + (job & 3);
            smoff = ((size_t)((su >> 3) * 32 + smhd) * 64 + (tid >> 3)) * 128 + (tid & 7) * 16 + 8 * (c & 1);
            const float* sp = F.in[I_SSSM] + smoff; sm0 = *(const GAS f32x4*)sp; sm1 = *(const GAS f32x4*)(sp + 4);
            const bf16* xbs = XBC + (size_t)smrow * CONVD + 2048 + (smhd >> 3) * 128 + (tid & 7) * 16 + 8 * (c & 1);
            smb0 = *(const GAS v2u*)xbs; smb1 = *(const GAS v2u*)(xbs + 4); smc0 = *(const GAS v2u*)(xbs + 512); smc1 = *(const GAS v2u*)(xbs + 516); }
        f32x4 acc_y[2];
#pragma unroll
        for (int t2 = 0; t2 < 2; ++t2) {
            const int it = 2 * ih + t2; f32x4 acc = (f32x4){0.f, 0.f, 0.f, 0.f};
#pragma unroll
            for (int ks = 0; ks < 4; ++ks) {
                const bf16x8 bfrag = acc_pair_bf16(st[2 * ks], st[2 * ks + 1]);
                const v2u a0 = *(const LAS v2u*)(L + OFF_CR + (16 * it + r15) * RSB + (32 * ks + 4 * g) * 2), a1 = *(const LAS v2u*)(L + OFF_CR + (16 * it + r15) * RSB + (32 * ks + 16 + 4 * g) * 2);
                acc = MFMA16(cat64(a0, a1), bfrag, acc); }
            const f32x4 c4 = *(const LAS f32x4*)&CS[16 * it + 4 * g];
            acc = acc * (f32x4){fexp_(c4[0]), fexp_(c4[1]), fexp_(c4[2]), fexp_(c4[3])};
#pragma unroll
            for (int ks = 0; ks < 2; ++ks) {
                if (ks <= ih) {
                    const bf16x8 a = *(const LAS bf16x8*)(L + OFF_W + (16 * it + r15) * RSW + (32 * ks + 8 * g) * 2);
                    const bf16x8 xf = tr16_pair(L + OFF_X + (32 * ks + 8 * g + qq) * RSX + (16 * ps + 4 * pp) * 2, L + OFF_X + (32 * ks + 8 * g + 4 + qq) * RSX + (16 * ps + 4 * pp) * 2);
                    acc = MFMA16(a, xf, acc); } }
            acc_y[t2] = acc;
        }
        { const float el = fexp_(csl);
          const bf16x8 xw0 = tr16_pair(L + OFF_XW + (8 * g + qq) * RSX + (16 * ps + 4 * pp) * 2, L + OFF_XW + (8 * g + 4 + qq) * RSX + (16 * ps + 4 * pp) * 2);
          const bf16x8 xw1 = tr16_pair(L + OFF_XW + (32 + 8 * g + qq) * RSX + (16 * ps + 4 * pp) * 2, L + OFF_XW + (32 + 8 * g + 4 + qq) * RSX + (16 * ps + 4 * pp) * 2);
#pragma unroll
          for (int stl = 0; stl < 8; ++stl) {
              const bf16x8 a0 = tr16_pair(L + OFF_BR + (8 * g + qq) * RSB + (16 * stl + 4 * pp) * 2, L + OFF_BR + (8 * g + 4 + qq) * RSB + (16 * stl + 4 * pp) * 2);
              const bf16x8 a1 = tr16_pair(L + OFF_BR + (32 + 8 * g + qq) * RSB + (16 * stl + 4 * pp) * 2, L + OFF_BR + (32 + 8 * g + 4 + qq) * RSB + (16 * stl + 4 * pp) * 2);
              f32x4 s = st[stl] * el; s = MFMA16(a0, xw0, s); st[stl] = MFMA16(a1, xw1, s); } }
        if (c + 1 < 32) SSD_P2(Ln);
#pragma unroll
        for (int t2 = 0; t2 < 2; ++t2)
#pragma unroll
            for (int reg = 0; reg < 4; ++reg) {
                const int i = 16 * (2 * ih + t2) + 4 * g + reg;
                const float xv = bf2f(*(const LAS bf16*)(L + OFF_X + i * RSX + (16 * ps + r15) * 2));
                *(LAS float*)(L0 + YT_OFF + i * 272 + (16 * ps + r15) * 4) = acc_y[t2][reg] + Dk * xv; }
        __syncthreads();
        if (c + 2 < 32) { SSD_STAGE(L); if (c + 3 < 32) SSD_LOAD(); }
        { const int ie = tid >> 3, oe = tid & 7;
          const f32x4 y0 = *(const LAS f32x4*)(L0 + YT_OFF + ie * 272 + 32 * oe), y1 = *(const LAS f32x4*)(L0 + YT_OFF + ie * 272 + 32 * oe + 16);
          float z[8]; unpack8(z8, z);
          float yg[8];
#pragma unroll
          for (int e = 0; e < 4; ++e) { yg[e] = y0[e] * siluf_(z[e]); yg[4 + e] = y1[e] * siluf_(z[4 + e]); }
          *(GAS v4u*)(Y1 + (size_t)(row0 + ie) * MI + hd * 64 + 8 * oe) = (v4u){pk2(yg[0], yg[1]), pk2(yg[2], yg[3]), pk2(yg[4], yg[5]), pk2(yg[6], yg[7])};
          float ss = 0.f;
#pragma unroll
          for (int e = 0; e < 8; ++e) ss += yg[e] * yg[e];
          ss += dppf<0xB1>(ss); ss += dppf<0x4E>(ss); ss += __shfl_xor(ss, 4);
          if (oe == 0) *(GAS f32x4*)(SS + (size_t)(row0 + ie) * 128 + hd * 4) = (f32x4){ss, 0.f, 0.f, 0.f};
          if (c + 1 < 32) z8 = *(const GAS v4u*)(PROJ + (size_t)(row0 + 64 + ie) * IN_O_PAD + hd * 64 + 8 * oe); }
        if (su0 >= 0) {
            const int p = tid >> 3;
            const float dts = DTB[(size_t)smrow * 32 + smhd], xvs = bf2f(XBC[(size_t)smrow * CONVD + smhd * 64 + p]);
            const float dAs = fexp_(-dts * fexp_(F.in[I_ALOG][smhd])), dtx = dts * xvs;
            const f32x4 bv0 = (f32x4){bflo(smb0.x), bfhi(smb0.x), bflo(smb0.y), bfhi(smb0.y)}, bv1 = (f32x4){bflo(smb1.x), bfhi(smb1.x), bflo(smb1.y), bfhi(smb1.y)};
            const f32x4 cv0 = (f32x4){bflo(smc0.x), bfhi(smc0.x), bflo(smc0.y), bfhi(smc0.y)}, cv1 = (f32x4){bflo(smc1.x), bfhi(smc1.x), bflo(smc1.y), bfhi(smc1.y)};
            const f32x4 n0 = sm0 * dAs + bv0 * dtx, n1 = sm1 * dAs + bv1 * dtx;
            float* so = F.out + O_SSMS + smoff; *(GAS f32x4*)so = n0; *(GAS f32x4*)(so + 4) = n1;
            const f32x4 pr = cv0 * n0 + cv1 * n1; const float yp = (pr[0] + pr[1]) + (pr[2] + pr[3]);
            smy = (c & 1) ? smy + yp : yp;
            if (c & 1) { float y = smy; y += dppf<0xB1>(y); y += dppf<0x4E>(y); y += __shfl_xor(y, 4);
                const float yg = (y + F.in[I_DSK][smhd] * xvs) * siluf_(bf2f(PROJ[(size_t)smrow * IN_O_PAD + smhd * 64 + p]));
                float ss = ((tid & 7) == 0) ? yg * yg : 0.f;
                if ((tid & 7) == 0) Y1[(size_t)smrow * MI + smhd * 64 + p] = (bf16)f2bf(yg);
                ss = wave_sum(ss); if (lane == 0) (void)__hip_atomic_fetch_add(SS + (size_t)smrow * 128 + smhd * 4, ss, __ATOMIC_RELAXED, __HIP_MEMORY_SCOPE_AGENT); }
        }
        __syncthreads();
    }
#undef SSD_LOAD
#undef SSD_STAGE
#undef SSD_P2
    if (ih == 0) {
        float* sp = F.out + O_SSMP + ((size_t)(b * 32 + hd) * 64 + 16 * ps + r15) * 128;
#pragma unroll
        for (int stl = 0; stl < 8; ++stl) *(f32x4*)(sp + 16 * stl + 4 * g) = st[stl];
    }
}

__device__ __forceinline__ void mix1_phase(const Ctx& F) {
    constexpr int NU0 = 256, NU1 = ROWS_S * 8;
    if (F.G == NU0 && !SAMPLEFIRST) { mix1_ssd_prompt(F, F.vcu >> 5, F.vcu & 31, F.vcu, NU0); return; }
    if (SAMPLEFIRST) { for (int u = F.vcu; u < NU1; u += F.G) mix1_ssd_sample(F, u >> 3, u & 7); for (int u = F.vcu; u < NU0; u += F.G) mix1_ssd_prompt(F, u >> 5, u & 31); return; }
    for (int u = F.vcu; u < NU0; u += F.G) mix1_ssd_prompt(F, u >> 5, u & 31);
    for (int u = F.vcu; u < NU1; u += F.G) mix1_ssd_sample(F, u >> 3, u & 7);
}
template <int NR> __device__ __forceinline__ void norm1_rows(const Ctx& F, int rowb) {
    bf16* Y1 = (bf16*)(F.ws + WS_Y1); const float* SS = (const float*)(F.ws + WS_SS); const float* mn = F.in[I_MNORM];
    v4u y8[NR][4]; float sv[NR];
#pragma unroll
    for (int r = 0; r < NR; ++r) { const int row = rowb + r; const GAS v4u* yp = (const GAS v4u*)(Y1 + (size_t)row * MI) + F.lane;
        if (row < ROWS_T) {
#pragma unroll
            for (int i = 0; i < 4; ++i) y8[r][i] = yp[64 * i];
            sv[r] = SS[(size_t)row * 128 + 2 * F.lane] + SS[(size_t)row * 128 + 2 * F.lane + 1]; }
        else { sv[r] = 0.f;
#pragma unroll
            for (int i = 0; i < 4; ++i) y8[r][i] = (v4u){0u, 0u, 0u, 0u}; } }
#pragma unroll
    for (int r = 0; r < NR; ++r) { const int row = rowb + r; GAS v4u* yp = (GAS v4u*)(Y1 + (size_t)row * MI) + F.lane;
        float s = sv[r];
        s += __shfl_xor(s, 1); s += __shfl_xor(s, 2); s += __shfl_xor(s, 4); s += __shfl_xor(s, 8);
        const float rs = row < ROWS_T ? frsq_(s * (1.f / 512.f) + EPS) : 0.f;
#pragma unroll
        for (int i = 0; i < 4; ++i) {
            const float rr = __shfl(rs, 16 * i); const int c = (i * 64 + F.lane) * 8;
            const f32x4 m0 = *(const f32x4*)(mn + c), m1 = *(const f32x4*)(mn + c + 4); const v4u yy = y8[r][i];
            v4u o;
            o.x = pk2(bflo(yy.x) * rr * m0[0], bfhi(yy.x) * rr * m0[1]); o.y = pk2(bflo(yy.y) * rr * m0[2], bfhi(yy.y) * rr * m0[3]);
            o.z = pk2(bflo(yy.z) * rr * m1[0], bfhi(yy.z) * rr * m1[1]); o.w = pk2(bflo(yy.w) * rr * m1[2], bfhi(yy.w) * rr * m1[3]);
            yp[64 * i] = o; }
    }
}
__device__ __forceinline__ void norm1_phase(const Ctx& F) {
    const int gw = F.vcu * NWAVES + F.wave, NGW = F.G * NWAVES;
    for (int rowb = gw * 4; rowb < ROWS_P; rowb += NGW * 4) norm1_rows<4>(F, rowb);
    for (int row = ROWS_P + gw; row < M_PAD; row += NGW) norm1_rows<1>(F, row);
}

template <int EPI>
__device__ __forceinline__ void sgemm_run(const Ctx& F, const bf16* A, int lda, const bf16* Bt, int K, int KS, int rb0, int nrb, int cb0, int ncb, int uoff,
                                          bf16* O, int ldc, const float* xin_p, const float* xin_s, float* XRp, const float* gate, const float* rsq = nullptr, const float* cbv = nullptr, int ldcb = 0, int wg0 = 0, int nwg = 0) {
    constexpr int RS = 528, OFF_A = 0, OFF_B = 64 * RS, STAGE = 96 * RS;
    LAS unsigned char* L = F.lds;
    const int tid = F.tid, lane = F.lane, w = F.wave, g = lane >> 4, r15 = lane & 15, rt = w >> 1, ct = w & 1;
    const int lr = tid >> 5, lo = tid & 31;
    const int total = nrb * ncb * KS, klen = K / KS, nch = klen / 256;
    for (int rep = 0; rep < (((REP2 & 32) && KS == 1) ? 2 : 1); ++rep) {
    const int NW = nwg > 0 ? nwg : F.G, li = F.bid - wg0;
    if (li < 0 || li >= NW) continue;
    int u = (NW - 1 - li) - (uoff % NW); if (u < 0) u += NW;
    for (; u < total; u += NW) {
        const int ks = u % KS, t = u / KS, cb = cb0 + t % ncb, rb = rb0 + t / ncb;
        const bf16* ap = A + (size_t)(64 * rb + lr) * lda + ks * klen + 8 * lo;
        const bf16* bp = Bt + (size_t)(32 * cb + lr) * K + ks * klen + 8 * lo;
        v4u a0[4], b0[2];
#pragma unroll
        for (int i = 0; i < 4; ++i) a0[i] = *(const GAS v4u*)(ap + (size_t)(16 * i) * lda);
#pragma unroll
        for (int i = 0; i < 2; ++i) b0[i] = *(const GAS v4u*)(bp + (size_t)(16 * i) * K);
        f32x4 acc = (f32x4){0.f, 0.f, 0.f, 0.f};
        for (int c = 0; c < nch; ++c) {
            LAS unsigned char* S = L + (c & 1) * STAGE;
#pragma unroll
            for (int i = 0; i < 4; ++i) *(LAS v4u*)(S + OFF_A + (lr + 16 * i) * RS + 16 * lo) = a0[i];
#pragma unroll
            for (int i = 0; i < 2; ++i) *(LAS v4u*)(S + OFF_B + (lr + 16 * i) * RS + 16 * lo) = b0[i];
            if (c + 1 < nch) { ap += 256; bp += 256;
#pragma unroll
                for (int i = 0; i < 4; ++i) a0[i] = *(const GAS v4u*)(ap + (size_t)(16 * i) * lda);
#pragma unroll
                for (int i = 0; i < 2; ++i) b0[i] = *(const GAS v4u*)(bp + (size_t)(16 * i) * K); }
            __syncthreads();
#pragma unroll
            for (int q = 0; q < 8; ++q) {
                const bf16x8 af = *(const LAS bf16x8*)(S + OFF_A + (16 * rt + r15) * RS + (32 * q + 8 * g) * 2), bf = *(const LAS bf16x8*)(S + OFF_B + (16 * ct + r15) * RS + (32 * q + 8 * g) * 2);
                acc = MFMA16(bf, af, acc); }
        }
        __syncthreads();
        const int token = 64 * rb + 16 * rt + r15, n = 32 * cb + 16 * ct + 4 * g;
        if (EPI == 3) { *(f32x4*)(XRp + (size_t)token * ldc + n) = acc; }
        else if (EPI == 4) { const float rstd = frsq_(rsq[token] * (1.f / D) + EPS); const f32x4 c4 = *(const f32x4*)(cbv + (size_t)(token >> 11) * ldcb + n); const f32x4 y = acc * rstd + c4;
            *(GAS v2u*)(O + (size_t)token * ldc + n) = (v2u){pk2(y[0], y[1]), pk2(y[2], y[3])}; }
        else if (EPI == 0 || EPI == 1) {
            if (EPI == 1) {
#pragma unroll
                for (int e = 0; e < 4; ++e) { const float r = fmaxf(acc[e], 0.f); acc[e] = r * r; } }
            *(GAS v2u*)(O + (size_t)token * ldc + n) = (v2u){pk2(acc[0], acc[1]), pk2(acc[2], acc[3])};
        } else {
            const f32x4 g4 = *(const f32x4*)(gate + (size_t)pg8::mod_row(token) * MODW + n);
            float* op = XRp + (size_t)token * D + n;
            if (KS == 1) { const float* xr = token < ROWS_P ? xin_p + (size_t)token * D : xin_s + (size_t)(token - ROWS_P) * D; *(f32x4*)op = *(const f32x4*)(xr + n) + g4 * acc; }
            else {
#pragma unroll
                for (int e = 0; e < 4; ++e) (void)__hip_atomic_fetch_add(op + e, g4[e] * acc[e], __ATOMIC_RELAXED, __HIP_MEMORY_SCOPE_AGENT); }
        }
    }
    }
}

constexpr int NPHASE = 18;
__global__ void __launch_bounds__(NTHR, 2) mega_fwd(Args args) {
    extern __shared__ __attribute__((aligned(16))) unsigned char lds_raw[];
    Ctx F;
    F.lds = (LAS unsigned char*)lds_raw;
    F.tid = threadIdx.x; F.lane = F.tid & 63; F.wave = __builtin_amdgcn_readfirstlane(F.tid >> 6);
    F.G = gridDim.x; F.bid = blockIdx.x; F.vcu = (F.G % 8 == 0) ? (F.bid % 8) * (F.G / 8) + F.bid / 8 : F.bid;
    F.in = args.in; F.out = args.out; F.ws = args.ws;
    volatile LAS unsigned* MISC = (volatile LAS unsigned*)(F.lds + MISC_OFF);
    for (int u = F.tid; u < (LDS_BYTES - LDSCTL_OFF) / 4; u += NTHR) ((LAS unsigned*)(F.lds + LDSCTL_OFF))[u] = 0u;
    __syncthreads();
    const int lo = args.ph_lo, hi = args.ph_hi;
    XcdBarrier bar; bar.bar = (unsigned*)(F.ws + WS_CTL) + CW_BAR; bar.x = 0; bar.st = nullptr;
    if (hi - lo > 1) bar = xcd_barrier_post((unsigned*)(F.ws + WS_CTL) + CW_BAR, MISC + 8);

    float* mod = (float*)(F.ws + WS_MOD);
    float* XR = (float*)(F.ws + WS_XR);
    float* modL1 = mod + (size_t)NMODROW * MODW;
#define IN(k) (lo <= (k) && (k) < hi)
#define SEAM(k) do { if ((k) + 1 < hi) { xcd_barrier(bar); if (REP2 & 64) xcd_barrier(bar); } } while (0)
#define GEMM_BF16(ACT, Aoff, Boff, Ooff, N_, LDC_, K_, RSi, CBo) do { pg8::Gemm g{(const bf16*)(F.ws + (Aoff)), (const bf16*)(F.ws + (Boff)), ROWS_P, (N_), (K_)}; pg8::StaticOrder S; S.init(ROWS_P, (N_), F.G, F.bid); \
        pg8::EpiBf16<ACT> E{(bf16*)(F.ws + (Ooff)), (LDC_), RSB + (size_t)(RSi) * M_PAD, CBB + (CBo), CB_LD}; pg8::gemm_phase<pg8::EpiBf16<ACT>, pg8::StaticOrder, PG8_ALIGN, PG8_SP2>(F.lds, g, S, E); } while (0)
#define GEMM_RES(XF32, Aoff, Boff, K_, xp_, gate_, XGoff, gnw_, smod_, RSi) do { pg8::Gemm g{(const bf16*)(F.ws + (Aoff)), (const bf16*)(F.ws + (Boff)), ROWS_P, D, (K_)}; pg8::StaticOrder S; S.init(ROWS_P, D, F.G, F.bid); \
        pg8::EpiRes<XF32> E{(const void*)(xp_), XRb, (gate_), (RSi) < 0 ? nullptr : (bf16*)(F.ws + (XGoff)), (gnw_), (smod_), RSB + (size_t)((RSi) < 0 ? 0 : (RSi)) * M_PAD}; pg8::gemm_phase<pg8::EpiRes<XF32>, pg8::StaticOrder, PG8_ALIGN, PG8_SP2>(F.lds, g, S, E); } while (0)
#define SG_BF16(ACT, Aoff, Boff, Ooff, LDC_, K_, rb0_, nrb_, nt0_, nnt_, uoff_) sgemm_run<ACT>(F, (const bf16*)(F.ws + (Aoff)), (K_), (const bf16*)(F.ws + (Boff)), (K_), 1, (rb0_), (nrb_), (nt0_), (nnt_), (uoff_), \
        (bf16*)(F.ws + (Ooff)), (LDC_), nullptr, nullptr, nullptr, nullptr)
#define SG_RES(Aoff, Boff, K_, KS_, xp_, xs_, gate_) sgemm_run<2>(F, (const bf16*)(F.ws + (Aoff)), (K_), (const bf16*)(F.ws + (Boff)), (K_), (KS_), 256, 2, 0, D / 32, 0, nullptr, 0, (xp_), (xs_), XR, (gate_))
#define SG_CB(idx, Boff, ncb_, CBo, uoff_, wg0_, nwg_) sgemm_run<3>(F, (const bf16*)(F.ws + WS_SHB) + (size_t)(idx) * 192 * 1024, 1024, (const bf16*)(F.ws + (Boff)), 1024, 1, 0, 1, 0, (ncb_), (uoff_), nullptr, CB_LD, nullptr, nullptr, CBB + (CBo), nullptr, nullptr, nullptr, 0, (wg0_), (nwg_))
    float* RSB = (float*)(F.ws + WS_RS); float* CBB = (float*)(F.ws + WS_CB);
    float* XRS = XR + (size_t)ROWS_P * D;
    bf16* XRb = (bf16*)XR;
    if (IN(0)) { p0_phase(F); if ((REP_MASK >> 0) & 1) { xcd_barrier(bar); p0_phase(F); } SEAM(0); }
    if (IN(1)) { xg_phase(F, F.in[I_XP], F.in[I_XS], F.in[I_NMIX], mod + 0 * D, mod + 1 * D);
                 SG_CB(0, WS_WIE, IN_E / 32, CB_OFF0, 0, 0, 0); SEAM(1); }
    if (IN(2)) { GEMM_BF16(0, WS_H, WS_WIE, WS_BIG, IN_E, IN_E, D, 0, CB_OFF0); SG_BF16(0, WS_H, WS_WIE, WS_BIG, IN_E, D, 256, 2, 0, IN_E / 32, 0);
                 if (F.G == 256) { SG_CB(1, WS_W1, FF / 32, CB_OFF1, 0, 128, 128); SG_CB(2, WS_WIO, IN_O / 32, CB_OFF2, 128, 128, 128); SG_CB(3, WS_W1 + 8 * MiB, FF / 32, CB_OFF3, 289, 128, 128); }
                 else { SG_CB(1, WS_W1, FF / 32, CB_OFF1, 0, 0, 0); SG_CB(2, WS_WIO, IN_O / 32, CB_OFF2, 128, 0, 0); SG_CB(3, WS_W1 + 8 * MiB, FF / 32, CB_OFF3, 289, 0, 0); } SEAM(2); }
    if (IN(3)) { mix0_phaseA(F); xcd_barrier(bar); mix0_phaseB(F); if ((REP_MASK >> 3) & 1) { xcd_barrier(bar); mix0_phaseA(F); xcd_barrier(bar); mix0_phaseB(F); } SEAM(3); }
    if (IN(4)) { GEMM_RES(true, WS_A2, WS_WOE, D, F.in[I_XP], mod + 2 * D, WS_H, F.in[I_NMLP], mod + 4 * D, 1); SG_RES(WS_A2, WS_WOE, D, 1, F.in[I_XP], F.in[I_XS], mod + 2 * D); SEAM(4); }
    if (IN(5)) { norm_sample_phase(F, WS_H, XRS, F.in[I_NMLP], mod + 3 * D, mod + 4 * D); if (REP2 & 128) { xcd_barrier(bar); norm_sample_phase(F, WS_H, XRS, F.in[I_NMLP], mod + 3 * D, mod + 4 * D); } SEAM(5); }
    if (IN(6)) { GEMM_BF16(1, WS_H, WS_W1, WS_BIG, FF, FF, D, 1, CB_OFF1); SG_BF16(1, WS_H, WS_W1, WS_BIG, FF, D, 256, 2, 0, FF / 32, 0); SEAM(6); }
    if (IN(7)) { GEMM_RES(false, WS_BIG, WS_W2, FF, XRb, mod + 5 * D, WS_H, F.in[I_NMIX] + D, modL1 + 1 * D, 2); SG_RES(WS_BIG, WS_W2, FF, 4, XR, XRS, mod + 5 * D); SEAM(7); }
    if (IN(8)) { norm_sample_phase(F, WS_H, XRS, F.in[I_NMIX] + D, modL1 + 0 * D, modL1 + 1 * D); if (REP2 & 128) { xcd_barrier(bar); norm_sample_phase(F, WS_H, XRS, F.in[I_NMIX] + D, modL1 + 0 * D, modL1 + 1 * D); } SEAM(8); }
    if (IN(9)) { GEMM_BF16(0, WS_H, WS_WIO, WS_BIG, 5120, IN_O_PAD, D, 2, CB_OFF2); SG_BF16(0, WS_H, WS_WIO, WS_BIG, IN_O_PAD, D, 256, 2, 0, IN_O / 32, 0);
                 sgemm_run<4>(F, (const bf16*)(F.ws + WS_H), D, (const bf16*)(F.ws + WS_WIO), D, 1, 0, 256, 160, 1, 2 * (IN_O / 32), (bf16*)(F.ws + WS_BIG), IN_O_PAD, nullptr, nullptr, nullptr, nullptr, RSB + (size_t)2 * M_PAD, CBB + CB_OFF2, CB_LD); SEAM(9); }
    if (IN(10)) { conv1_phase(F); if ((REP_MASK >> 10) & 1) { xcd_barrier(bar); conv1_phase(F); } SEAM(10); }
    if (IN(11)) { mix1_phase(F); if ((REP_MASK >> 11) & 1) { xcd_barrier(bar); mix1_phase(F); } SEAM(11); }
    if (IN(12)) { norm1_phase(F); SEAM(12); }
    if (IN(13)) { GEMM_RES(false, WS_Y1, WS_WOO, MI, XRb, modL1 + 2 * D, WS_H3, F.in[I_NMLP] + D, modL1 + 4 * D, 3); SG_RES(WS_Y1, WS_WOO, MI, 4, XR, XRS, modL1 + 2 * D); SEAM(13); }
    if (IN(14)) { norm_sample_phase(F, WS_H3, XRS, F.in[I_NMLP] + D, modL1 + 3 * D, modL1 + 4 * D); SEAM(14); }
    if (IN(15)) { GEMM_BF16(1, WS_H3, WS_W1 + 8 * MiB, WS_BIG, FF, FF, D, 3, CB_OFF3); SG_BF16(1, WS_H3, WS_W1 + 8 * MiB, WS_BIG, FF, D, 256, 2, 0, FF / 32, 0); SEAM(15); }
    if (IN(16)) { GEMM_RES(false, WS_BIG, WS_W2 + 8 * MiB, FF, XRb, modL1 + 5 * D, WS_H, nullptr, nullptr, -1); SG_RES(WS_BIG, WS_W2 + 8 * MiB, FF, 4, XR, XRS, modL1 + 5 * D); SEAM(16); }
    if (IN(17)) { final_phase(F); }
#undef IN
#undef SEAM
}

extern "C" void kernel_launch(void* const* d_in, const int* in_sizes, int n_in, void* d_out, int out_size, void* d_ws, size_t ws_size, hipStream_t stream) {
    static int grid = 0;
    if (grid == 0) {
        if (n_in != 28 || out_size != (int)O_END || ws_size < WS_END) { fprintf(stderr, "kernel_launch: unexpected shapes: n_in %d out %d ws %zu\n", n_in, out_size, ws_size); grid = -1; return; }
        int dev = 0, cus = 0, per_cu = 0;
        if (hipGetDevice(&dev) != hipSuccess || hipDeviceGetAttribute(&cus, hipDeviceAttributeMultiprocessorCount, dev) != hipSuccess) { grid = -1; return; }
        if (hipFuncSetAttribute((const void*)mega_fwd, hipFuncAttributeMaxDynamicSharedMemorySize, LDS_BYTES) != hipSuccess) { fprintf(stderr, "kernel_launch: hipFuncSetAttribute failed\n"); grid = -1; return; }
        if (hipOccupancyMaxActiveBlocksPerMultiprocessor(&per_cu, (const void*)mega_fwd, NTHR, LDS_BYTES) != hipSuccess || per_cu < 1)
            fprintf(stderr, "kernel_launch: occupancy query reports %d workgroups per CU\n", per_cu);
        (void)hipGetLastError();
        grid = cus;
    }
    if (grid < 0) return;
    (void)hipMemsetAsync((char*)d_ws + WS_CTL, 0, CTL_ZERO_BYTES, stream);
    Args a{};
    for (int i = 0; i < 28; ++i) a.in[i] = (const float*)d_in[i];
    a.out = (float*)d_out; a.ws = (unsigned char*)d_ws;
#if MK_ONE_LAUNCH
    a.ph_lo = 0; a.ph_hi = NPHASE;
    hipLaunchKernelGGL(mega_fwd, dim3(grid), dim3(NTHR), LDS_BYTES, stream, a);
#else
    for (int ph = 0; ph < NPHASE; ++ph) { a.ph_lo = ph; a.ph_hi = ph + 1; hipLaunchKernelGGL(mega_fwd, dim3(grid), dim3(NTHR), LDS_BYTES, stream, a); }
#endif
}
```

Baseline: 1.495 ms.

## Overlap sample norms with GEMMs, fold mamba norm weight, restructure epilogues

Sample-row RMSNorm phases are published and awaited around the prompt GEMMs instead of running as separate barrier phases. The Mamba gated-norm weight is folded into the transposed output-projection weight, with the per-group rstd applied in the split-K sgemm epilogue, which removes the norm1 phase on 256-CU grids. Several other changes ride along: the bf16 epilogue prefetches its bias and row-sum vectors into LDS during the last K step, the residual epilogue uses 16-byte stores with a permuted B layout, and the adaLN GEMM processes 64 columns per task. The CB sgemm runs with 16 A rows, and the P0 split ratio and barrier ordering are tuned. The risks are correctness of the new permutation and sync ordering, plus higher register pressure in the epilogues.

```diff
diff --git a/kernel.hip b/kernel.hip
--- a/kernel.hip
+++ b/kernel.hip
@@ -36,18 +36,23 @@
 
 template <int ACT> struct EpiBf16 {
     static constexpr bool PERM = true, AFTER_DRAIN = false;
+    static constexpr int XOFF = 133120;
     bf16_t* O; int ldc; const float* rs; const float* cb; int ldcb;
-    __device__ __forceinline__ void operator()(const f32x4 (&acc)[2][2][4][2], const Unit& u, int wr, int wc, int fr, int fq) const {
+    __device__ __forceinline__ void prefetch(PG8_LAS unsigned char* lds, const Unit& u, int wid, int lane) const {
+        if (wid == 0) __builtin_amdgcn_global_load_lds((const unsigned*)(cb + (size_t)(u.pm >> 3) * ldcb + u.pn * BM + 4 * lane), (PG8_LAS unsigned*)(lds + XOFF), 16, 0, 0);
+        else if (wid == 1) __builtin_amdgcn_global_load_lds((const unsigned*)(rs + u.pm * BM + 4 * lane), (PG8_LAS unsigned*)(lds + XOFF + 1024), 16, 0, 0);
+    }
+    __device__ __forceinline__ void operator()(const f32x4 (&acc)[2][2][4][2], const Unit& u, int wr, int wc, int fr, int fq, PG8_LAS unsigned char* lds) const {
         const int row0 = u.pm * BM + wr * 64 + fr; const int col0 = u.pn * BM + wc * 32 + 8 * fq;
-        const float* cbr = cb + (size_t)(u.pm >> 3) * ldcb + col0;
+        const PG8_LAS float* cbl = (const PG8_LAS float*)(lds + XOFF) + wc * 32 + 8 * fq; const PG8_LAS float* rsl = (const PG8_LAS float*)(lds + XOFF + 1024) + wr * 64 + fr;
         f32x4 cv[2][2];
 #pragma unroll
-        for (int bj = 0; bj < 2; ++bj) { cv[bj][0] = *(const f32x4*)(cbr + bj * HALF); cv[bj][1] = *(const f32x4*)(cbr + bj * HALF + 4); }
+        for (int bj = 0; bj < 2; ++bj) { cv[bj][0] = *(const PG8_LAS f32x4*)(cbl + bj * HALF); cv[bj][1] = *(const PG8_LAS f32x4*)(cbl + bj * HALF + 4); }
 #pragma unroll
         for (int ai = 0; ai < 2; ++ai)
 #pragma unroll
             for (int m = 0; m < 4; ++m) { const int row = row0 + ai * HALF + m * 16; bf16_t* rowp = O + (size_t)row * ldc + col0;
-                const float rstd = __builtin_amdgcn_rsqf(rs[row] * (1.0f / 1024.0f) + 1e-6f);
+                const float rstd = __builtin_amdgcn_rsqf(rsl[ai * HALF + m * 16] * (1.0f / 1024.0f) + 1e-6f);
 #pragma unroll
                 for (int bj = 0; bj < 2; ++bj) { f32x4 v0 = acc[ai][bj][m][0] * rstd + cv[bj][0], v1 = acc[ai][bj][m][1] * rstd + cv[bj][1];
                     if (ACT == 1) {
@@ -59,35 +64,48 @@
 };
 
 template <bool XIN_F32> struct EpiRes {
-    static constexpr bool PERM = false, AFTER_DRAIN = false;
+    static constexpr bool PERM = true, AFTER_DRAIN = false;
     const void* xin; bf16_t* out; const float* gate;
     bf16_t* xg; const float* gnw; const float* smod; float* rs_out;
-    __device__ __forceinline__ void operator()(const f32x4 (&acc)[2][2][4][2], const Unit& u, int wr, int wc, int fr, int fq) const {
-        typedef unsigned u32x2v __attribute__((ext_vector_type(2)));
-        const int col0 = u.pn * BM + wc * 32 + 4 * fq; const int b = u.pm >> 3;
+    __device__ __forceinline__ void prefetch(PG8_LAS unsigned char*, const Unit&, int, int) const {}
+    __device__ __forceinline__ void operator()(const f32x4 (&acc)[2][2][4][2], const Unit& u, int wr, int wc, int fr, int fq, PG8_LAS unsigned char*) const {
+        const int col0 = u.pn * BM + wc * 32 + 8 * fq; const int b = u.pm >> 3;
         const float* gr = gate + (size_t)b * 6144;
         f32x4 g4[2][2], gm[2][2];
 #pragma unroll
         for (int bj = 0; bj < 2; ++bj)
 #pragma unroll
-            for (int n = 0; n < 2; ++n) { const int c = col0 + bj * HALF + n * 16; g4[bj][n] = *(const f32x4*)(gr + c);
+            for (int n = 0; n < 2; ++n) { const int c = col0 + bj * HALF + n * 4; g4[bj][n] = *(const f32x4*)(gr + c);
                 if (xg) gm[bj][n] = *(const f32x4*)(gnw + c) * (*(const f32x4*)(smod + (size_t)b * 6144 + c) + 1.0f); }
 #pragma unroll
         for (int ai = 0; ai < 2; ++ai)
 #pragma unroll
-            for (int m = 0; m < 4; ++m) { const int row = u.pm * BM + ai * HALF + wr * 64 + m * 16 + fr; float ss = 0.f;
-#pragma unroll
-                for (int bj = 0; bj < 2; ++bj)
-#pragma unroll
-                    for (int n = 0; n < 2; ++n) { const int c = col0 + bj * HALF + n * 16; f32x4 x4;
-                        if (XIN_F32) x4 = *(const f32x4*)((const float*)xin + (size_t)row * 1024 + c);
-                        else { const u32x2v xb = *(const u32x2v*)((const bf16_t*)xin + (size_t)row * 1024 + c);
-                            x4 = (f32x4){__builtin_bit_cast(float, xb.x << 16), __builtin_bit_cast(float, xb.x & 0xffff0000u), __builtin_bit_cast(float, xb.y << 16), __builtin_bit_cast(float, xb.y & 0xffff0000u)}; }
-                        const f32x4 o4 = x4 + g4[bj][n] * acc[ai][bj][m][n];
-                        u32x2v ow; ow.x = cvt_pk_bf16(o4[0], o4[1]); ow.y = cvt_pk_bf16(o4[2], o4[3]); *(u32x2v*)(out + (size_t)row * 1024 + c) = ow;
-                        if (xg) { ss += (o4[0] * o4[0] + o4[1] * o4[1]) + (o4[2] * o4[2] + o4[3] * o4[3]); const f32x4 y = o4 * gm[bj][n];
-                            u32x2v w; w.x = cvt_pk_bf16(y[0], y[1]); w.y = cvt_pk_bf16(y[2], y[3]); *(u32x2v*)(xg + (size_t)row * 1024 + c) = w; } }
+        for (int mh = 0; mh < (XIN_F32 ? 4 : 1); ++mh) {
+            constexpr int NM = XIN_F32 ? 1 : 4;
+            u32x4 xb[4][2]; f32x4 xf[1][2][2];
+#pragma unroll
+            for (int mm = 0; mm < NM; ++mm)
+#pragma unroll
+                for (int bj = 0; bj < 2; ++bj) { const int m = mh * NM + mm; const int row = u.pm * BM + ai * HALF + wr * 64 + m * 16 + fr;
+                    if (XIN_F32) { const float* xp = (const float*)xin + (size_t)row * 1024 + col0 + bj * HALF; xf[mm][bj][0] = *(const f32x4*)xp; xf[mm][bj][1] = *(const f32x4*)(xp + 4); }
+                    else xb[mm][bj] = *(const u32x4*)((const bf16_t*)xin + (size_t)row * 1024 + col0 + bj * HALF); }
+#pragma unroll
+            for (int mm = 0; mm < NM; ++mm) { const int m = mh * NM + mm; const int row = u.pm * BM + ai * HALF + wr * 64 + m * 16 + fr; float ss = 0.f;
+#pragma unroll
+                for (int bj = 0; bj < 2; ++bj) { const int c = col0 + bj * HALF; f32x4 x0, x1;
+                    if (XIN_F32) { x0 = xf[mm][bj][0]; x1 = xf[mm][bj][1]; }
+                    else { const u32x4 xv = xb[mm][bj];
+                        x0 = (f32x4){__builtin_bit_cast(float, xv.x << 16), __builtin_bit_cast(float, xv.x & 0xffff0000u), __builtin_bit_cast(float, xv.y << 16), __builtin_bit_cast(float, xv.y & 0xffff0000u)};
+                        x1 = (f32x4){__builtin_bit_cast(float, xv.z << 16), __builtin_bit_cast(float, xv.z & 0xffff0000u), __builtin_bit_cast(float, xv.w << 16), __builtin_bit_cast(float, xv.w & 0xffff0000u)}; }
+                    const f32x4 o0 = x0 + g4[bj][0] * acc[ai][bj][m][0], o1 = x1 + g4[bj][1] * acc[ai][bj][m][1];
+                    u32x4 ow; ow.x = cvt_pk_bf16(o0[0], o0[1]); ow.y = cvt_pk_bf16(o0[2], o0[3]); ow.z = cvt_pk_bf16(o1[0], o1[1]); ow.w = cvt_pk_bf16(o1[2], o1[3]);
+                    *(u32x4*)(out + (size_t)row * 1024 + c) = ow;
+                    if (xg) { ss += ((o0[0] * o0[0] + o0[1] * o0[1]) + (o0[2] * o0[2] + o0[3] * o0[3])) + ((o1[0] * o1[0] + o1[1] * o1[1]) + (o1[2] * o1[2] + o1[3] * o1[3]));
+                        const f32x4 y0 = o0 * gm[bj][0], y1 = o1 * gm[bj][1];
+                        u32x4 w; w.x = cvt_pk_bf16(y0[0], y0[1]); w.y = cvt_pk_bf16(y0[2], y0[3]); w.z = cvt_pk_bf16(y1[0], y1[1]); w.w = cvt_pk_bf16(y1[2], y1[3]);
+                        *(u32x4*)(xg + (size_t)row * 1024 + c) = w; } }
                 if (xg) { ss += __shfl_xor(ss, 16); ss += __shfl_xor(ss, 32); if (fq == 0) (void)__hip_atomic_fetch_add(rs_out + row, ss, __ATOMIC_RELAXED, __HIP_MEMORY_SCOPE_AGENT); } }
+        }
     }
 };
 
@@ -152,6 +170,7 @@
             const char* a2 = last ? nA : cA + (size_t)(t + 2) * kstep; const char* b2 = last ? nB : cB + (size_t)(t + 2) * kstep;
             const char* a3 = a2 + kstep; const char* b3 = b2 + kstep;
             if (last && has_next) S.a_ready(nxt);
+            if (last) E.prefetch(lds, cur, wid, lane);
             if constexpr (SP2) {
             PG8_LDB(B0, 0, 0); PG8_LDB(B1, 0, 1); PG8_SCHED; PG8_LDA(At, 0, 0); PG8_STAGE(PG8_SA(1, 1), a1 + hstep, voffA);
             PG8_WAIT_V(8); PG8_WAIT_L(0); PG8_BAR; PG8_MMA(0, 0, At, B0); PG8_MMA(0, 1, At, B1); PG8_BAR; PG8_SCHED;
@@ -181,7 +200,7 @@
             }
         }
         if constexpr (ALIGN_EPI) { if (wr == 0) PG8_BAR; }
-        if constexpr (!Epi::AFTER_DRAIN) { E(acc, cur, wr, wc, fr, fq); S.done(cur); }
+        if constexpr (!Epi::AFTER_DRAIN) { E(acc, cur, wr, wc, fr, fq, lds); S.done(cur); }
         if (!has_next) break;
 #pragma unroll
         for (int a = 0; a < 2; ++a)
@@ -355,8 +374,8 @@
             const unsigned tg = og / nx;
             if (og + 1u == (tg + 1u) * nx) xb_add(&bar[XB_TOPGEN], 1u);
             else XB_SPIN(xb_ld(&bar[XB_TOPGEN]) == tg, bar);
+            xb_add(&bar[XB_XGEN(b.x)], 1u);
             __builtin_amdgcn_fence(__ATOMIC_ACQUIRE, "agent");
-            xb_add(&bar[XB_XGEN(b.x)], 1u);
             asm volatile("s_waitcnt vmcnt(0)" ::: "memory");
         } else {
             XB_SPIN(xb_ld(&bar[XB_XGEN(b.x)]) == gen, bar);
@@ -374,13 +393,13 @@
 };
 enum { I_XP = 0, I_XS, I_CP, I_CS, I_SHG, I_SSC, I_SSSM, I_SMC, I_ADAW, I_ADAB, I_NMIX, I_NMLP, I_NFIN, I_WIE, I_HLB, I_HGN, I_SCW, I_WOE, I_WIO, I_MCW, I_MCB, I_DTB, I_ALOG, I_DSK, I_MNORM, I_WOO, I_W1, I_W2 };
 
-__device__ __forceinline__ void p0_transpose_item(const float* W, int K, int N, bf16* WT, LAS float* scr, int item, int lane) {
+__device__ __forceinline__ void p0_transpose_item(const float* W, int K, int N, bf16* WT, LAS float* scr, int item, int lane, const float* kscale = nullptr) {
     const int nblk = N / 32, kb = item / nblk, nb = item % nblk, k0 = 64 * kb, n0 = 32 * nb;
     f32x4 v[8];
 #pragma unroll
     for (int i = 0; i < 8; ++i) v[i] = *(const GAS f32x4*)(W + (size_t)(k0 + 8 * i + (lane >> 3)) * N + n0 + 4 * (lane & 7));
 #pragma unroll
-    for (int i = 0; i < 8; ++i) { LAS float* d = scr + (8 * i + (lane >> 3)) * 33 + 4 * (lane & 7); d[0] = v[i].x; d[1] = v[i].y; d[2] = v[i].z; d[3] = v[i].w; }
+    for (int i = 0; i < 8; ++i) { LAS float* d = scr + (8 * i + (lane >> 3)) * 33 + 4 * (lane & 7); const float ks = kscale ? kscale[k0 + 8 * i + (lane >> 3)] : 1.f; d[0] = v[i].x * ks; d[1] = v[i].y * ks; d[2] = v[i].z * ks; d[3] = v[i].w * ks; }
     LDS_WAIT(); asm volatile("" ::: "memory");
     const int c = lane & 7;
 #pragma unroll
@@ -393,50 +412,64 @@
 
 __device__ __forceinline__ void p0_phase(const Ctx& F) {
     float* mod = (float*)(F.ws + WS_MOD);
-    for (int task = F.bid; task < 384; task += F.G) {
-        const int l = task / 192, n0 = (task % 192) * 32;
+    for (int task = F.bid; task < 192; task += F.G) {
+        const int l = task / 96, n0 = (task % 96) * 64;
         const float* W = F.in[I_ADAW] + (size_t)l * 1024 * 6144;
-        f32x16 acc[5];
+        f32x16 acc[5][2];
 #pragma unroll
         for (int rt = 0; rt < 5; ++rt)
 #pragma unroll
-            for (int e = 0; e < 16; ++e) acc[rt][e] = 0.f;
+            for (int t = 0; t < 2; ++t)
+#pragma unroll
+                for (int e = 0; e < 16; ++e) acc[rt][t][e] = 0.f;
         const int r = F.lane & 31, h = F.lane >> 5;
-        float wn[8];
-#pragma unroll
-        for (int j = 0; j < 8; ++j) wn[j] = W[(size_t)(F.wave * 128 + 8 * h + j) * 6144 + n0 + r];
+        float wn[2][8];
+        const unsigned wofs = (unsigned)((F.wave * 128 + 8 * h) * 6144 + n0 + r);
+#pragma unroll
+        for (int t = 0; t < 2; ++t)
+#pragma unroll
+            for (int j = 0; j < 8; ++j) wn[t][j] = W[wofs + (unsigned)(j * 6144 + 32 * t)];
+#pragma unroll 1
         for (int ks = 0; ks < 8; ++ks) {
             const int kb = F.wave * 128 + ks * 16 + 8 * h;
-            const bf16x8 bfrag = pack8(wn);
+            const bf16x8 bfrag0 = pack8(wn[0]), bfrag1 = pack8(wn[1]);
             if (ks + 1 < 8) {
 #pragma unroll
-                for (int j = 0; j < 8; ++j) wn[j] = W[(size_t)(kb + 16 + j) * 6144 + n0 + r]; }
+                for (int t = 0; t < 2; ++t)
+#pragma unroll
+                    for (int j = 0; j < 8; ++j) wn[t][j] = W[wofs + (unsigned)((ks + 1) * 16 * 6144 + j * 6144 + 32 * t)]; }
 #pragma unroll
             for (int rt = 0; rt < 5; ++rt) {
                 const int row = rt * 32 + r; float cv[8];
                 if (row < NMODROW) {
-                    const float* cp = row < 8 ? F.in[I_CP] + (size_t)row * 1024 : F.in[I_CS] + (size_t)(row - 8) * 1024;
-                    const f32x4 a = *(const f32x4*)(cp + kb), b = *(const f32x4*)(cp + kb + 4);
+                    f32x4 a, b;
+                    if (rt == 0) { const float* cp = row < 8 ? F.in[I_CP] + (size_t)row * 1024 : F.in[I_CS] + (size_t)(row - 8) * 1024; a = *(const f32x4*)(cp + kb); b = *(const f32x4*)(cp + kb + 4); }
+                    else { const unsigned idx = (unsigned)((row - 8) * 1024 + kb); const float* cs = F.in[I_CS]; a = *(const f32x4*)(cs + idx); b = *(const f32x4*)(cs + idx + 4); }
 #pragma unroll
                     for (int e = 0; e < 4; ++e) { cv[e] = siluf_(a[e]); cv[4 + e] = siluf_(b[e]); }
                 } else {
 #pragma unroll
                     for (int e = 0; e < 8; ++e) cv[e] = 0.f;
                 }
-                acc[rt] = __builtin_amdgcn_mfma_f32_32x32x16_bf16(pack8(cv), bfrag, acc[rt], 0, 0, 0);
+                const bf16x8 af = pack8(cv);
+                acc[rt][0] = __builtin_amdgcn_mfma_f32_32x32x16_bf16(af, bfrag0, acc[rt][0], 0, 0, 0);
+                acc[rt][1] = __builtin_amdgcn_mfma_f32_32x32x16_bf16(af, bfrag1, acc[rt][1], 0, 0, 0);
+                if (rt == 1 || rt == 3) __builtin_amdgcn_sched_barrier(0);
             }
         }
         LAS float* red = (LAS float*)F.lds;
 #pragma unroll
-        for (int rt = 0; rt < 5; ++rt) {
-#pragma unroll
-            for (int e = 0; e < 16; ++e) red[(F.wave * 16 + e) * 64 + F.lane] = acc[rt][e];
+        for (int rt = 0; rt < 5; ++rt)
+#pragma unroll
+        for (int t = 0; t < 2; ++t) {
+#pragma unroll
+            for (int e = 0; e < 16; ++e) red[(F.wave * 16 + e) * 64 + F.lane] = acc[rt][t][e];
             __syncthreads();
             for (int s = F.tid; s < 1024; s += NTHR) {
                 float sum = 0.f;
 #pragma unroll
                 for (int w = 0; w < 8; ++w) sum += red[w * 1024 + s];
-                const int reg = s >> 6, ln = s & 63; const int row = rt * 32 + (reg & 3) + 8 * (reg >> 2) + 4 * (ln >> 5); const int n = n0 + (ln & 31);
+                const int reg = s >> 6, ln = s & 63; const int row = rt * 32 + (reg & 3) + 8 * (reg >> 2) + 4 * (ln >> 5); const int n = n0 + 32 * t + (ln & 31);
                 if (row < NMODROW) { const float val = sum + F.in[I_ADAB][l * MODW + n]; mod[((size_t)l * NMODROW + row) * MODW + n] = val;
                     const int chunk = n >> 10; if (chunk == 0 || chunk == 3) ((bf16*)(F.ws + WS_SHB))[((size_t)(l * 2 + (chunk == 3)) * 192 + row) * 1024 + (n & 1023)] = (bf16)f2bf(val); }
             }
@@ -448,18 +481,18 @@
     const int gw = F.vcu * NWAVES + F.wave, NGW = F.G * NWAVES;
     constexpr int I0 = 16 * 112, I1 = 16 * 32, I2 = 16 * 161, I3 = 32 * 32, I4 = 16 * 128, I5 = 64 * 32;
     constexpr int NITEMS = I0 + I1 + I2 + I3 + 2 * I4 + 2 * I5;
-    const bool split = (F.G == 256); constexpr int NPASS1 = 5 * 2048;
+    const bool split = (F.G == 256); constexpr int NPASS1 = 6 * 2048;
     for (int pass = 0; pass < 2; ++pass) {
     int it0, istep, iend;
     if (!split) { if (pass) break; it0 = gw; istep = NGW; iend = NITEMS; }
     else if (pass == 0) { it0 = gw; istep = NGW; iend = NPASS1; }
-    else { if (F.bid < 128) break; it0 = NPASS1 + (F.bid - 128) * NWAVES + F.wave; istep = 128 * NWAVES; iend = NITEMS; }
+    else { if (F.bid < 192) break; it0 = NPASS1 + (F.bid - 192) * NWAVES + F.wave; istep = 64 * NWAVES; iend = NITEMS; }
     for (int it = it0; it < iend; it += istep) {
         int r = it;
         if (r < I0) { p0_transpose_item(F.in[I_WIE], 1024, IN_E, (bf16*)(F.ws + WS_WIE), scr, r, F.lane); continue; } r -= I0;
         if (r < I1) { p0_transpose_item(F.in[I_WOE], 1024, 1024, (bf16*)(F.ws + WS_WOE), scr, r, F.lane); continue; } r -= I1;
         if (r < I2) { p0_transpose_item(F.in[I_WIO], 1024, IN_O, (bf16*)(F.ws + WS_WIO), scr, r, F.lane); continue; } r -= I2;
-        if (r < I3) { p0_transpose_item(F.in[I_WOO], 2048, 1024, (bf16*)(F.ws + WS_WOO), scr, r, F.lane); continue; } r -= I3;
+        if (r < I3) { p0_transpose_item(F.in[I_WOO], 2048, 1024, (bf16*)(F.ws + WS_WOO), scr, r, F.lane, F.in[I_MNORM]); continue; } r -= I3;
         if (r < 2 * I4) { const int l = r / I4; p0_transpose_item(F.in[I_W1] + (size_t)l * 1024 * FF, 1024, FF, (bf16*)(F.ws + WS_W1 + l * 8 * MiB), scr, r % I4, F.lane); continue; } r -= 2 * I4;
         { const int l = r / I5; p0_transpose_item(F.in[I_W2] + (size_t)l * FF * 1024, FF, 1024, (bf16*)(F.ws + WS_W2 + l * 8 * MiB), scr, r % I5, F.lane); }
     }
@@ -505,6 +538,27 @@
 #pragma unroll
     for (int j = 0; j < 4; ++j) g4[j] = *(const f32x4*)(g + 4 * (F.lane + 64 * j));
     for (int row = ROWS_P + gw; row < M_PAD; row += NGW) norm_rows<1>(F, hoff, row, xs, xs, g4, mod_sh, mod_s);
+}
+__device__ __forceinline__ void norm_sample_publish(const Ctx& F, size_t hoff, const float* xs, const float* g, const float* mod_sh, const float* mod_s, int slot) {
+    if (F.vcu * NWAVES >= ROWS_S) return;
+    { const int gw = F.vcu * NWAVES + F.wave, NGW = F.G * NWAVES;
+      f32x4 g4[4];
+#pragma unroll
+      for (int j = 0; j < 4; ++j) g4[j] = *(const f32x4*)(g + 4 * (F.lane + 64 * j));
+      for (int row = ROWS_P + gw; row < ROWS_T; row += NGW) norm_rows<1>(F, hoff, row, xs, xs, g4, mod_sh, mod_s); }
+    asm volatile("s_waitcnt vmcnt(0)" ::: "memory");
+    __syncthreads();
+    if (F.tid == 0) {
+        __builtin_amdgcn_fence(__ATOMIC_RELEASE, "agent"); asm volatile("s_waitcnt vmcnt(0)" ::: "memory");
+        (void)__hip_atomic_fetch_add((unsigned*)(F.ws + WS_CTL) + 12288 + 64 * slot, 1u, RLX_AGENT); }
+}
+__device__ __forceinline__ void norm_sample_wait(const Ctx& F, int slot) {
+    const unsigned nown = (ROWS_S + NWAVES - 1) / NWAVES, nexp = (unsigned)F.G < nown ? (unsigned)F.G : nown;
+    if (F.tid == 0) {
+        unsigned* cnt = (unsigned*)(F.ws + WS_CTL) + 12288 + 64 * slot; unsigned sp = 0;
+        while (__hip_atomic_load(cnt, RLX_AGENT) < nexp) { __builtin_amdgcn_s_sleep(2); if (++sp > (1u << 20)) break; }
+        __builtin_amdgcn_fence(__ATOMIC_ACQUIRE, "agent"); asm volatile("s_waitcnt vmcnt(0)" ::: "memory"); }
+    __syncthreads();
 }
 template <int NR> __device__ __forceinline__ void xg_rows(const Ctx& F, int rowb, const float* xp, const f32x4 (&g4)[4], const float* mod_s) {
     bf16* H = (bf16*)(F.ws + WS_H); float* RS = (float*)(F.ws + WS_RS);
@@ -706,7 +760,18 @@
     f32x4 st[8];
 #pragma unroll
     for (int i = 0; i < 8; ++i) st[i] = (f32x4){0.f, 0.f, 0.f, 0.f};
-    for (int sp = 0; sp < seg; ++sp) {
+    int sp = 0;
+    for (; sp + 1 < seg; sp += 2) {
+        const float* ss = SSEG + (size_t)(unit - seg + sp) * 16384 + (size_t)(w * 8 * 64 + lane) * 4; const float* dd = DSEG + (unit - seg + sp) * 128;
+        f32x4 sv[8], sw[8], dv[8], dw[8];
+#pragma unroll
+        for (int kt8 = 0; kt8 < 8; ++kt8) { sv[kt8] = *(const GAS f32x4*)(ss + kt8 * 256); sw[kt8] = *(const GAS f32x4*)(ss + 16384 + kt8 * 256); }
+#pragma unroll
+        for (int kt8 = 0; kt8 < 8; ++kt8) { dv[kt8] = *(const f32x4*)(dd + 16 * kt8 + 4 * g); dw[kt8] = *(const f32x4*)(dd + 128 + 16 * kt8 + 4 * g); }
+#pragma unroll
+        for (int kt8 = 0; kt8 < 8; ++kt8) st[kt8] = (st[kt8] * dv[kt8] + sv[kt8]) * dw[kt8] + sw[kt8];
+    }
+    if (sp < seg) {
         const float* ss = SSEG + (size_t)(unit - seg + sp) * 16384 + (size_t)(w * 8 * 64 + lane) * 4; const float* dd = DSEG + (unit - seg + sp) * 128;
         f32x4 sv[8];
 #pragma unroll
@@ -871,14 +936,19 @@
     if (F.tid >= 416) return;
     if (F.tid >= 384) {
         const int hd = F.tid - 384; const float A = -fexp_(F.in[I_ALOG][hd]), dtb = F.in[I_DTB][hd];
-        for (int unit = F.vcu; unit < ROWS_T / 64; unit += F.G) {
+        for (int unit = F.vcu; unit < ROWS_P / 64; unit += F.G) {
             const int row0 = unit * 64; float run = 0.f;
+            unsigned short raw[64];
+#pragma unroll
+            for (int e = 0; e < 64; ++e) raw[e] = PROJ[(size_t)(row0 + e) * IN_O_PAD + 5120 + hd];
+            const size_t o = (size_t)((row0 >> 11) * 32 + hd) * SEQ + (row0 & (SEQ - 1));
+#pragma unroll
             for (int r8 = 0; r8 < 64; r8 += 8) {
-                unsigned short raw[8];
-#pragma unroll
-                for (int e = 0; e < 8; ++e) raw[e] = PROJ[(size_t)(row0 + r8 + e) * IN_O_PAD + 5120 + hd];
-#pragma unroll
-                for (int e = 0; e < 8; ++e) { const float dt = softplusf_(bf2f(raw[e]) + dtb); run += dt * A; DTB[(size_t)(row0 + r8 + e) * 32 + hd] = dt; CSB[(size_t)(row0 + r8 + e) * 32 + hd] = run; }
+                float dtv[8], csv[8];
+#pragma unroll
+                for (int e = 0; e < 8; ++e) { dtv[e] = softplusf_(bf2f(raw[r8 + e]) + dtb); run += dtv[e] * A; csv[e] = run; }
+                *(GAS f32x4*)(DTB + o + r8) = (f32x4){dtv[0], dtv[1], dtv[2], dtv[3]}; *(GAS f32x4*)(DTB + o + r8 + 4) = (f32x4){dtv[4], dtv[5], dtv[6], dtv[7]};
+                *(GAS f32x4*)(CSB + o + r8) = (f32x4){csv[0], csv[1], csv[2], csv[3]}; *(GAS f32x4*)(CSB + o + r8 + 4) = (f32x4){csv[4], csv[5], csv[6], csv[7]};
             }
         }
         return;
@@ -888,18 +958,18 @@
     float w0[8], w1[8], w2[8], w3[8], bs8[8];
 #pragma unroll
     for (int e = 0; e < 8; ++e) { w0[e] = wp[c0 + e]; w1[e] = wp[CONVD + c0 + e]; w2[e] = wp[2 * CONVD + c0 + e]; w3[e] = wp[3 * CONVD + c0 + e]; bs8[e] = F.in[I_MCB][c0 + e]; }
-    for (int unit = F.vcu; unit < ROWS_P / 16; unit += F.G) {
-        const int row0 = unit * 16; const bool head = (row0 & (SEQ - 1)) == 0;
-        v4u raw[19];
-#pragma unroll
-        for (int e = 0; e < 19; ++e) raw[e] = (e < 3 && head) ? (v4u){0u, 0u, 0u, 0u} : *(const GAS v4u*)(PROJ + (size_t)(row0 - 3 + e) * IN_O_PAD + 2048 + c0);
+    for (int unit = F.vcu; unit < ROWS_P / 32; unit += F.G) {
+        const int row0 = unit * 32; const bool head = (row0 & (SEQ - 1)) == 0;
+        v4u raw[35];
+#pragma unroll
+        for (int e = 0; e < 35; ++e) raw[e] = (e < 3 && head) ? (v4u){0u, 0u, 0u, 0u} : *(const GAS v4u*)(PROJ + (size_t)(row0 - 3 + e) * IN_O_PAD + 2048 + c0);
         float u1[8], u2[8], u3[8];
         unpack8(raw[0], u3); unpack8(raw[1], u2); unpack8(raw[2], u1);
 #pragma unroll
-        for (int rr = 0; rr < 16; ++rr) {
+        for (int rr = 0; rr < 32; ++rr) {
             const int row = row0 + rr; float u0[8];
             unpack8(raw[3 + rr], u0);
-            if (rr == 15 && (row & (SEQ - 1)) == SEQ - 1) {
+            if (rr == 31 && (row & (SEQ - 1)) == SEQ - 1) {
                 float* so = F.out + O_MCP + (size_t)(row >> 11) * 3 * CONVD + c0;
 #pragma unroll
                 for (int e = 0; e < 8; ++e) { so[e] = u2[e]; so[CONVD + e] = u1[e]; so[2 * CONVD + e] = u0[e]; } }
@@ -935,25 +1005,29 @@
     const bf16* xb = XBC + (size_t)row * CONVD; const bf16* pr = PROJ + (size_t)row * IN_O_PAD;
     f32x4 s0[4][4];
 #pragma unroll
-    for (int hh = 0; hh < 4; ++hh) { const float* sp = F.in[I_SSSM] + ((size_t)(bs * 32 + 4 * hq + hh) * 64 + p) * 128 + sq * 16;
-#pragma unroll
-        for (int j4 = 0; j4 < 4; ++j4) s0[hh][j4] = *(const f32x4*)(sp + j4 * 4); }
+    for (int hh = 0; hh < 4; ++hh) { const float* sp = F.in[I_SSSM] + ((size_t)(bs * 32 + 4 * hq + hh) * 64 + p) * 128 + sq * 4;
+#pragma unroll
+        for (int j4 = 0; j4 < 4; ++j4) s0[hh][j4] = *(const f32x4*)(sp + j4 * 32); }
     f32x4 Bv[4], Cv[4];
 #pragma unroll
-    for (int j4 = 0; j4 < 4; ++j4) { const v2u b4 = *(const GAS v2u*)(xb + 2048 + g * 128 + sq * 16 + j4 * 4), c4 = *(const GAS v2u*)(xb + 2560 + g * 128 + sq * 16 + j4 * 4);
+    for (int j4 = 0; j4 < 4; ++j4) { const v2u b4 = *(const GAS v2u*)(xb + 2048 + g * 128 + sq * 4 + j4 * 32), c4 = *(const GAS v2u*)(xb + 2560 + g * 128 + sq * 4 + j4 * 32);
         Bv[j4] = (f32x4){bflo(b4.x), bfhi(b4.x), bflo(b4.y), bfhi(b4.y)}; Cv[j4] = (f32x4){bflo(c4.x), bfhi(c4.x), bflo(c4.y), bfhi(c4.y)}; }
+    float alg4[4], dsk4[4], dtb4[4]; unsigned xr4[4], zr4[4], dr4[4];
+#pragma unroll
+    for (int hh = 0; hh < 4; ++hh) { const int hd = 4 * hq + hh; alg4[hh] = F.in[I_ALOG][hd]; dsk4[hh] = F.in[I_DSK][hd]; dtb4[hh] = F.in[I_DTB][hd];
+        xr4[hh] = xb[hd * 64 + p]; zr4[hh] = pr[hd * 64 + p]; dr4[hh] = pr[5120 + hd]; }
 #pragma unroll
     for (int hh = 0; hh < 4; ++hh) {
         const int hd = 4 * hq + hh;
-        const float A = -fexp_(F.in[I_ALOG][hd]), Dk = F.in[I_DSK][hd], dtb = F.in[I_DTB][hd];
-        const float xv = bf2f(xb[hd * 64 + p]), dt = softplusf_(bf2f(pr[5120 + hd]) + dtb), dA = fexp_(dt * A), dtx = dt * xv;
-        float* s1 = F.out + O_SSMS + ((size_t)(bs * 32 + hd) * 64 + p) * 128 + sq * 16;
+        const float A = -fexp_(alg4[hh]), Dk = dsk4[hh], dtb = dtb4[hh];
+        const float xv = bf2f(xr4[hh]), dt = softplusf_(bf2f(dr4[hh]) + dtb), dA = fexp_(dt * A), dtx = dt * xv;
+        float* s1 = F.out + O_SSMS + ((size_t)(bs * 32 + hd) * 64 + p) * 128 + sq * 4;
         f32x4 ya = (f32x4){0.f, 0.f, 0.f, 0.f};
 #pragma unroll
-        for (int j4 = 0; j4 < 4; ++j4) { const f32x4 s = s0[hh][j4] * dA + Bv[j4] * dtx; *(f32x4*)(s1 + j4 * 4) = s; ya += Cv[j4] * s; }
+        for (int j4 = 0; j4 < 4; ++j4) { const f32x4 s = s0[hh][j4] * dA + Bv[j4] * dtx; *(f32x4*)(s1 + j4 * 32) = s; ya += Cv[j4] * s; }
         float y = (ya[0] + ya[1]) + (ya[2] + ya[3]);
-        y += __shfl_xor(y, 1); y += __shfl_xor(y, 2); y += __shfl_xor(y, 4);
-        const float yg = (y + Dk * xv) * siluf_(bf2f(pr[hd * 64 + p]));
+        y += dppf<0xB1>(y); y += dppf<0x4E>(y); y += __shfl_xor(y, 4);
+        const float yg = (y + Dk * xv) * siluf_(bf2f(zr4[hh]));
         if (sq == 0) { Y1[(size_t)row * MI + hd * 64 + p] = (bf16)f2bf(yg); yl[hh * 64 + p] = yg * yg; }
     }
     __syncthreads();
@@ -983,10 +1057,10 @@
     const int jb = tid >> 4, ob = tid & 15, jx = tid >> 3, ox = tid & 7;
     const bf16* gB = XBC + (size_t)(b * SEQ + jb) * CONVD + 2048 + grp * 128 + 8 * ob;
     const bf16* gX = XBC + (size_t)(b * SEQ + jx) * CONVD + hd * 64 + 8 * ox;
-    const float* gS = (tid < 64 ? CSB : DTB) + (size_t)(b * SEQ + (tid & 63)) * 32 + hd;
+    const float* gS = (tid < 64 ? CSB : DTB) + (size_t)(b * 32 + hd) * SEQ + (tid & 63);
     v4u B0, B1, C0, C1, X0; float sv = 0.f;
 #define SSD_LOAD() do { B0 = *(const GAS v4u*)gB; B1 = *(const GAS v4u*)(gB + (size_t)32 * CONVD); C0 = *(const GAS v4u*)(gB + 512); C1 = *(const GAS v4u*)(gB + 512 + (size_t)32 * CONVD); X0 = *(const GAS v4u*)gX; \
-        if (tid < 128) sv = *gS; gB += (size_t)64 * CONVD; gX += (size_t)64 * CONVD; gS += 64 * 32; } while (0)
+        if (tid < 128) sv = *gS; gB += (size_t)64 * CONVD; gX += (size_t)64 * CONVD; gS += 64; } while (0)
 #define SSD_STAGE(Ls) do { *(LAS v4u*)((Ls) + OFF_BR + jb * RSB + 16 * ob) = B0; *(LAS v4u*)((Ls) + OFF_BR + (jb + 32) * RSB + 16 * ob) = B1; \
         *(LAS v4u*)((Ls) + OFF_CR + jb * RSB + 16 * ob) = C0; *(LAS v4u*)((Ls) + OFF_CR + (jb + 32) * RSB + 16 * ob) = C1; *(LAS v4u*)((Ls) + OFF_X + jx * RSX + 16 * ox) = X0; \
         if (tid < 128) *(LAS float*)((Ls) + (tid < 64 ? OFF_CS : OFF_DT) + 4 * (tid & 63)) = sv; } while (0)
@@ -1068,11 +1142,11 @@
 #pragma unroll
           for (int e = 0; e < 8; ++e) ss += yg[e] * yg[e];
           ss += dppf<0xB1>(ss); ss += dppf<0x4E>(ss); ss += __shfl_xor(ss, 4);
-          if (oe == 0) *(GAS f32x4*)(SS + (size_t)(row0 + ie) * 128 + hd * 4) = (f32x4){ss, 0.f, 0.f, 0.f};
+          if (oe == 0) SS[(size_t)(b * 32 + hd) * SEQ + c * 64 + ie] = ss;
           if (c + 1 < 32) z8 = *(const GAS v4u*)(PROJ + (size_t)(row0 + 64 + ie) * IN_O_PAD + hd * 64 + 8 * oe); }
         if (su0 >= 0) {
             const int p = tid >> 3;
-            const float dts = DTB[(size_t)smrow * 32 + smhd], xvs = bf2f(XBC[(size_t)smrow * CONVD + smhd * 64 + p]);
+            const float dts = softplusf_(bf2f(PROJ[(size_t)smrow * IN_O_PAD + 5120 + smhd]) + F.in[I_DTB][smhd]), xvs = bf2f(XBC[(size_t)smrow * CONVD + smhd * 64 + p]);
             const float dAs = fexp_(-dts * fexp_(F.in[I_ALOG][smhd])), dtx = dts * xvs;
             const f32x4 bv0 = (f32x4){bflo(smb0.x), bfhi(smb0.x), bflo(smb0.y), bfhi(smb0.y)}, bv1 = (f32x4){bflo(smb1.x), bfhi(smb1.x), bflo(smb1.y), bfhi(smb1.y)};
             const f32x4 cv0 = (f32x4){bflo(smc0.x), bfhi(smc0.x), bflo(smc0.y), bfhi(smc0.y)}, cv1 = (f32x4){bflo(smc1.x), bfhi(smc1.x), bflo(smc1.y), bfhi(smc1.y)};
@@ -1098,9 +1172,47 @@
     }
 }
 
+
+__device__ __forceinline__ void mix1_group_arrive(const Ctx& F, int b, int hd) {
+    unsigned* cnt = (unsigned*)(F.ws + WS_CTL) + 8192 + 64 * (b * 4 + (hd >> 3));
+    asm volatile("s_waitcnt vmcnt(0)" ::: "memory");
+    __syncthreads();
+    if (F.tid == 0) {
+        __builtin_amdgcn_fence(__ATOMIC_RELEASE, "agent"); asm volatile("s_waitcnt vmcnt(0)" ::: "memory");
+        (void)__hip_atomic_fetch_add(cnt, 1u, RLX_AGENT); }
+}
+__device__ __forceinline__ void mix1_group_norm(const Ctx& F, int b, int hd) {
+    bf16* Y1 = (bf16*)(F.ws + WS_Y1); const float* SS = (const float*)(F.ws + WS_SS);
+    const int g = hd >> 3, part = hd & 7;
+    unsigned* cnt = (unsigned*)(F.ws + WS_CTL) + 8192 + 64 * (b * 4 + g);
+    if (F.tid == 0) {
+        unsigned sp = 0;
+        while (__hip_atomic_load(cnt, RLX_AGENT) < 8u) { __builtin_amdgcn_s_sleep(2); if (++sp > (1u << 20)) break; }
+        __builtin_amdgcn_fence(__ATOMIC_ACQUIRE, "agent"); asm volatile("s_waitcnt vmcnt(0)" ::: "memory");
+    }
+    __syncthreads();
+    const int row0 = b * SEQ + part * 256 + F.wave * 32;
+    for (int r4 = 0; r4 < 32; r4 += 4) {
+        v4u y8[4]; float sv[4];
+#pragma unroll
+        for (int r = 0; r < 4; ++r) { const int row = row0 + r4 + r;
+            y8[r] = *(const GAS v4u*)(Y1 + (size_t)row * MI + g * 512 + 8 * F.lane);
+            sv[r] = SS[(size_t)(b * 32 + 8 * g + (F.lane & 7)) * SEQ + (row & (SEQ - 1))]; }
+#pragma unroll
+        for (int r = 0; r < 4; ++r) { const int row = row0 + r4 + r;
+            float s = sv[r]; s += dppf<0xB1>(s); s += dppf<0x4E>(s); s += __shfl_xor(s, 4);
+            const float rs = frsq_(s * (1.f / 512.f) + EPS); const v4u yy = y8[r];
+            *(GAS v4u*)(Y1 + (size_t)row * MI + g * 512 + 8 * F.lane) = (v4u){pk2(bflo(yy.x) * rs, bfhi(yy.x) * rs), pk2(bflo(yy.y) * rs, bfhi(yy.y) * rs), pk2(bflo(yy.z) * rs, bfhi(yy.z) * rs), pk2(bflo(yy.w) * rs, bfhi(yy.w) * rs)}; }
+    }
+}
 __device__ __forceinline__ void mix1_phase(const Ctx& F) {
     constexpr int NU0 = 256, NU1 = ROWS_S * 8;
     if (F.G == NU0 && !SAMPLEFIRST) { mix1_ssd_prompt(F, F.vcu >> 5, F.vcu & 31, F.vcu, NU0); return; }
+    if (SAMPLEFIRST && F.G == NU0) {
+        const int b = F.vcu >> 5, hd = F.vcu & 31;
+        if ((hd >> 3) & 1) { for (int u = F.vcu; u < NU1; u += F.G) mix1_ssd_sample(F, u >> 3, u & 7); mix1_ssd_prompt(F, b, hd); mix1_group_arrive(F, b, hd); }
+        else { mix1_ssd_prompt(F, b, hd); mix1_group_arrive(F, b, hd); for (int u = F.vcu; u < NU1; u += F.G) mix1_ssd_sample(F, u >> 3, u & 7); }
+        mix1_group_norm(F, b, hd); return; }
     if (SAMPLEFIRST) { for (int u = F.vcu; u < NU1; u += F.G) mix1_ssd_sample(F, u >> 3, u & 7); for (int u = F.vcu; u < NU0; u += F.G) mix1_ssd_prompt(F, u >> 5, u & 31); return; }
     for (int u = F.vcu; u < NU0; u += F.G) mix1_ssd_prompt(F, u >> 5, u & 31);
     for (int u = F.vcu; u < NU1; u += F.G) mix1_ssd_sample(F, u >> 3, u & 7);
@@ -1113,7 +1225,7 @@
         if (row < ROWS_T) {
 #pragma unroll
             for (int i = 0; i < 4; ++i) y8[r][i] = yp[64 * i];
-            sv[r] = SS[(size_t)row * 128 + 2 * F.lane] + SS[(size_t)row * 128 + 2 * F.lane + 1]; }
+            sv[r] = (F.lane & 1) ? 0.f : SS[(size_t)((row >> 11) * 32 + (F.lane >> 1)) * SEQ + (row & (SEQ - 1))]; }
         else { sv[r] = 0.f;
 #pragma unroll
             for (int i = 0; i < 4; ++i) y8[r][i] = (v4u){0u, 0u, 0u, 0u}; } }
@@ -1127,18 +1239,17 @@
             const float rr = __shfl(rs, 16 * i); const int c = (i * 64 + F.lane) * 8;
             const f32x4 m0 = *(const f32x4*)(mn + c), m1 = *(const f32x4*)(mn + c + 4); const v4u yy = y8[r][i];
             v4u o;
-            o.x = pk2(bflo(yy.x) * rr * m0[0], bfhi(yy.x) * rr * m0[1]); o.y = pk2(bflo(yy.y) * rr * m0[2], bfhi(yy.y) * rr * m0[3]);
-            o.z = pk2(bflo(yy.z) * rr * m1[0], bfhi(yy.z) * rr * m1[1]); o.w = pk2(bflo(yy.w) * rr * m1[2], bfhi(yy.w) * rr * m1[3]);
+            o.x = pk2(bflo(yy.x) * rr, bfhi(yy.x) * rr); o.y = pk2(bflo(yy.y) * rr, bfhi(yy.y) * rr);
+            o.z = pk2(bflo(yy.z) * rr, bfhi(yy.z) * rr); o.w = pk2(bflo(yy.w) * rr, bfhi(yy.w) * rr);
             yp[64 * i] = o; }
     }
 }
 __device__ __forceinline__ void norm1_phase(const Ctx& F) {
     const int gw = F.vcu * NWAVES + F.wave, NGW = F.G * NWAVES;
     for (int rowb = gw * 4; rowb < ROWS_P; rowb += NGW * 4) norm1_rows<4>(F, rowb);
-    for (int row = ROWS_P + gw; row < M_PAD; row += NGW) norm1_rows<1>(F, row);
-}
-
-template <int EPI>
+}
+
+template <int EPI, int AROWS = 64>
 __device__ __forceinline__ void sgemm_run(const Ctx& F, const bf16* A, int lda, const bf16* Bt, int K, int KS, int rb0, int nrb, int cb0, int ncb, int uoff,
                                           bf16* O, int ldc, const float* xin_p, const float* xin_s, float* XRp, const float* gate, const float* rsq = nullptr, const float* cbv = nullptr, int ldcb = 0, int wg0 = 0, int nwg = 0) {
     constexpr int RS = 528, OFF_A = 0, OFF_B = 64 * RS, STAGE = 96 * RS;
@@ -1156,30 +1267,31 @@
         const bf16* bp = Bt + (size_t)(32 * cb + lr) * K + ks * klen + 8 * lo;
         v4u a0[4], b0[2];
 #pragma unroll
-        for (int i = 0; i < 4; ++i) a0[i] = *(const GAS v4u*)(ap + (size_t)(16 * i) * lda);
+        for (int i = 0; i < AROWS / 16; ++i) a0[i] = *(const GAS v4u*)(ap + (size_t)(16 * i) * lda);
 #pragma unroll
         for (int i = 0; i < 2; ++i) b0[i] = *(const GAS v4u*)(bp + (size_t)(16 * i) * K);
         f32x4 acc = (f32x4){0.f, 0.f, 0.f, 0.f};
         for (int c = 0; c < nch; ++c) {
             LAS unsigned char* S = L + (c & 1) * STAGE;
 #pragma unroll
-            for (int i = 0; i < 4; ++i) *(LAS v4u*)(S + OFF_A + (lr + 16 * i) * RS + 16 * lo) = a0[i];
+            for (int i = 0; i < AROWS / 16; ++i) *(LAS v4u*)(S + OFF_A + (lr + 16 * i) * RS + 16 * lo) = a0[i];
 #pragma unroll
             for (int i = 0; i < 2; ++i) *(LAS v4u*)(S + OFF_B + (lr + 16 * i) * RS + 16 * lo) = b0[i];
             if (c + 1 < nch) { ap += 256; bp += 256;
 #pragma unroll
-                for (int i = 0; i < 4; ++i) a0[i] = *(const GAS v4u*)(ap + (size_t)(16 * i) * lda);
+                for (int i = 0; i < AROWS / 16; ++i) a0[i] = *(const GAS v4u*)(ap + (size_t)(16 * i) * lda);
 #pragma unroll
                 for (int i = 0; i < 2; ++i) b0[i] = *(const GAS v4u*)(bp + (size_t)(16 * i) * K); }
             __syncthreads();
+            if (16 * rt < AROWS) {
 #pragma unroll
             for (int q = 0; q < 8; ++q) {
                 const bf16x8 af = *(const LAS bf16x8*)(S + OFF_A + (16 * rt + r15) * RS + (32 * q + 8 * g) * 2), bf = *(const LAS bf16x8*)(S + OFF_B + (16 * ct + r15) * RS + (32 * q + 8 * g) * 2);
-                acc = MFMA16(bf, af, acc); }
+                acc = MFMA16(bf, af, acc); } }
         }
         __syncthreads();
         const int token = 64 * rb + 16 * rt + r15, n = 32 * cb + 16 * ct + 4 * g;
-        if (EPI == 3) { *(f32x4*)(XRp + (size_t)token * ldc + n) = acc; }
+        if (EPI == 3) { if (16 * rt < AROWS) *(f32x4*)(XRp + (size_t)token * ldc + n) = acc; }
         else if (EPI == 4) { const float rstd = frsq_(rsq[token] * (1.f / D) + EPS); const f32x4 c4 = *(const f32x4*)(cbv + (size_t)(token >> 11) * ldcb + n); const f32x4 y = acc * rstd + c4;
             *(GAS v2u*)(O + (size_t)token * ldc + n) = (v2u){pk2(y[0], y[1]), pk2(y[2], y[3])}; }
         else if (EPI == 0 || EPI == 1) {
@@ -1192,8 +1304,13 @@
             float* op = XRp + (size_t)token * D + n;
             if (KS == 1) { const float* xr = token < ROWS_P ? xin_p + (size_t)token * D : xin_s + (size_t)(token - ROWS_P) * D; *(f32x4*)op = *(const f32x4*)(xr + n) + g4 * acc; }
             else {
-#pragma unroll
-                for (int e = 0; e < 4; ++e) (void)__hip_atomic_fetch_add(op + e, g4[e] * acc[e], __ATOMIC_RELAXED, __HIP_MEMORY_SCOPE_AGENT); }
+                float gs = 1.f;
+                if (rsq) { float sq = 0.f;
+#pragma unroll
+                    for (int h8 = 0; h8 < 8; ++h8) sq += rsq[(size_t)token * 128 + (8 * ks + h8) * 4];
+                    gs = frsq_(sq * (1.f / 512.f) + EPS); }
+#pragma unroll
+                for (int e = 0; e < 4; ++e) (void)__hip_atomic_fetch_add(op + e, g4[e] * acc[e] * gs, __ATOMIC_RELAXED, __HIP_MEMORY_SCOPE_AGENT); }
         }
     }
     }
@@ -1226,7 +1343,7 @@
 #define SG_BF16(ACT, Aoff, Boff, Ooff, LDC_, K_, rb0_, nrb_, nt0_, nnt_, uoff_) sgemm_run<ACT>(F, (const bf16*)(F.ws + (Aoff)), (K_), (const bf16*)(F.ws + (Boff)), (K_), 1, (rb0_), (nrb_), (nt0_), (nnt_), (uoff_), \
         (bf16*)(F.ws + (Ooff)), (LDC_), nullptr, nullptr, nullptr, nullptr)
 #define SG_RES(Aoff, Boff, K_, KS_, xp_, xs_, gate_) sgemm_run<2>(F, (const bf16*)(F.ws + (Aoff)), (K_), (const bf16*)(F.ws + (Boff)), (K_), (KS_), 256, 2, 0, D / 32, 0, nullptr, 0, (xp_), (xs_), XR, (gate_))
-#define SG_CB(idx, Boff, ncb_, CBo, uoff_, wg0_, nwg_) sgemm_run<3>(F, (const bf16*)(F.ws + WS_SHB) + (size_t)(idx) * 192 * 1024, 1024, (const bf16*)(F.ws + (Boff)), 1024, 1, 0, 1, 0, (ncb_), (uoff_), nullptr, CB_LD, nullptr, nullptr, CBB + (CBo), nullptr, nullptr, nullptr, 0, (wg0_), (nwg_))
+#define SG_CB(idx, Boff, ncb_, CBo, uoff_, wg0_, nwg_) sgemm_run<3, 16>(F, (const bf16*)(F.ws + WS_SHB) + (size_t)(idx) * 192 * 1024, 1024, (const bf16*)(F.ws + (Boff)), 1024, 1, 0, 1, 0, (ncb_), (uoff_), nullptr, CB_LD, nullptr, nullptr, CBB + (CBo), nullptr, nullptr, nullptr, 0, (wg0_), (nwg_))
     float* RSB = (float*)(F.ws + WS_RS); float* CBB = (float*)(F.ws + WS_CB);
     float* XRS = XR + (size_t)ROWS_P * D;
     bf16* XRb = (bf16*)XR;
@@ -1238,18 +1355,18 @@
                  else { SG_CB(1, WS_W1, FF / 32, CB_OFF1, 0, 0, 0); SG_CB(2, WS_WIO, IN_O / 32, CB_OFF2, 128, 0, 0); SG_CB(3, WS_W1 + 8 * MiB, FF / 32, CB_OFF3, 289, 0, 0); } SEAM(2); }
     if (IN(3)) { mix0_phaseA(F); xcd_barrier(bar); mix0_phaseB(F); if ((REP_MASK >> 3) & 1) { xcd_barrier(bar); mix0_phaseA(F); xcd_barrier(bar); mix0_phaseB(F); } SEAM(3); }
     if (IN(4)) { GEMM_RES(true, WS_A2, WS_WOE, D, F.in[I_XP], mod + 2 * D, WS_H, F.in[I_NMLP], mod + 4 * D, 1); SG_RES(WS_A2, WS_WOE, D, 1, F.in[I_XP], F.in[I_XS], mod + 2 * D); SEAM(4); }
-    if (IN(5)) { norm_sample_phase(F, WS_H, XRS, F.in[I_NMLP], mod + 3 * D, mod + 4 * D); if (REP2 & 128) { xcd_barrier(bar); norm_sample_phase(F, WS_H, XRS, F.in[I_NMLP], mod + 3 * D, mod + 4 * D); } SEAM(5); }
-    if (IN(6)) { GEMM_BF16(1, WS_H, WS_W1, WS_BIG, FF, FF, D, 1, CB_OFF1); SG_BF16(1, WS_H, WS_W1, WS_BIG, FF, D, 256, 2, 0, FF / 32, 0); SEAM(6); }
+    if (IN(6)) { norm_sample_publish(F, WS_H, XRS, F.in[I_NMLP], mod + 3 * D, mod + 4 * D, 0);
+                 GEMM_BF16(1, WS_H, WS_W1, WS_BIG, FF, FF, D, 1, CB_OFF1); norm_sample_wait(F, 0); SG_BF16(1, WS_H, WS_W1, WS_BIG, FF, D, 256, 2, 0, FF / 32, 0); SEAM(6); }
     if (IN(7)) { GEMM_RES(false, WS_BIG, WS_W2, FF, XRb, mod + 5 * D, WS_H, F.in[I_NMIX] + D, modL1 + 1 * D, 2); SG_RES(WS_BIG, WS_W2, FF, 4, XR, XRS, mod + 5 * D); SEAM(7); }
-    if (IN(8)) { norm_sample_phase(F, WS_H, XRS, F.in[I_NMIX] + D, modL1 + 0 * D, modL1 + 1 * D); if (REP2 & 128) { xcd_barrier(bar); norm_sample_phase(F, WS_H, XRS, F.in[I_NMIX] + D, modL1 + 0 * D, modL1 + 1 * D); } SEAM(8); }
-    if (IN(9)) { GEMM_BF16(0, WS_H, WS_WIO, WS_BIG, 5120, IN_O_PAD, D, 2, CB_OFF2); SG_BF16(0, WS_H, WS_WIO, WS_BIG, IN_O_PAD, D, 256, 2, 0, IN_O / 32, 0);
+    if (IN(9)) { norm_sample_publish(F, WS_H, XRS, F.in[I_NMIX] + D, modL1 + 0 * D, modL1 + 1 * D, 1);
+                 GEMM_BF16(0, WS_H, WS_WIO, WS_BIG, 5120, IN_O_PAD, D, 2, CB_OFF2); norm_sample_wait(F, 1); SG_BF16(0, WS_H, WS_WIO, WS_BIG, IN_O_PAD, D, 256, 2, 0, IN_O / 32, 0);
                  sgemm_run<4>(F, (const bf16*)(F.ws + WS_H), D, (const bf16*)(F.ws + WS_WIO), D, 1, 0, 256, 160, 1, 2 * (IN_O / 32), (bf16*)(F.ws + WS_BIG), IN_O_PAD, nullptr, nullptr, nullptr, nullptr, RSB + (size_t)2 * M_PAD, CBB + CB_OFF2, CB_LD); SEAM(9); }
     if (IN(10)) { conv1_phase(F); if ((REP_MASK >> 10) & 1) { xcd_barrier(bar); conv1_phase(F); } SEAM(10); }
     if (IN(11)) { mix1_phase(F); if ((REP_MASK >> 11) & 1) { xcd_barrier(bar); mix1_phase(F); } SEAM(11); }
-    if (IN(12)) { norm1_phase(F); SEAM(12); }
-    if (IN(13)) { GEMM_RES(false, WS_Y1, WS_WOO, MI, XRb, modL1 + 2 * D, WS_H3, F.in[I_NMLP] + D, modL1 + 4 * D, 3); SG_RES(WS_Y1, WS_WOO, MI, 4, XR, XRS, modL1 + 2 * D); SEAM(13); }
-    if (IN(14)) { norm_sample_phase(F, WS_H3, XRS, F.in[I_NMLP] + D, modL1 + 3 * D, modL1 + 4 * D); SEAM(14); }
-    if (IN(15)) { GEMM_BF16(1, WS_H3, WS_W1 + 8 * MiB, WS_BIG, FF, FF, D, 3, CB_OFF3); SG_BF16(1, WS_H3, WS_W1 + 8 * MiB, WS_BIG, FF, D, 256, 2, 0, FF / 32, 0); SEAM(15); }
+    if (IN(12) && F.G != 256) { norm1_phase(F); SEAM(12); }
+    if (IN(13)) { GEMM_RES(false, WS_Y1, WS_WOO, MI, XRb, modL1 + 2 * D, WS_H3, F.in[I_NMLP] + D, modL1 + 4 * D, 3); sgemm_run<2>(F, (const bf16*)(F.ws + WS_Y1), MI, (const bf16*)(F.ws + WS_WOO), MI, 4, 256, 2, 0, D / 32, 0, nullptr, 0, XR, XRS, XR, modL1 + 2 * D, (const float*)(F.ws + WS_SS)); SEAM(13); }
+    if (IN(15)) { norm_sample_publish(F, WS_H3, XRS, F.in[I_NMLP] + D, modL1 + 3 * D, modL1 + 4 * D, 2);
+                 GEMM_BF16(1, WS_H3, WS_W1 + 8 * MiB, WS_BIG, FF, FF, D, 3, CB_OFF3); norm_sample_wait(F, 2); SG_BF16(1, WS_H3, WS_W1 + 8 * MiB, WS_BIG, FF, D, 256, 2, 0, FF / 32, 0); SEAM(15); }
     if (IN(16)) { GEMM_RES(false, WS_BIG, WS_W2 + 8 * MiB, FF, XRb, modL1 + 5 * D, WS_H, nullptr, nullptr, -1); SG_RES(WS_BIG, WS_W2 + 8 * MiB, FF, 4, XR, XRS, modL1 + 5 * D); SEAM(16); }
     if (IN(17)) { final_phase(F); }
 #undef IN
```

Measured after the change: 1.388 ms. 7.2% less time.
